# Optimization experiments

Hardware: AMD Instinct MI355X
Metric: run time of the kernel (lower is better)

The kernel has to match this reference:

```python
import jax
import jax.numpy as jnp
from jax import lax


D_MODEL = 1024
BATCH = 8
SEQ = 2048
DEPTH = 4

GRID_W = 64
CTX_LEN = 256
N_MIXERS = 3
N_HEADS = 16
N_KV_HEADS = 4
HEAD_DIM = D_MODEL // N_HEADS
Q_GROUP = N_HEADS // N_KV_HEADS
ROPE_FREQS = HEAD_DIM // 4
ROPE_THETA = 10000.0
Q_BLOCK = 128
CONV_WIDTH = 31
D_RNN = D_MODEL
N_LRU_BLOCKS = 4
LRU_BLOCK = D_RNN // N_LRU_BLOCKS
LRU_CONV_WIDTH = 4
LRU_C = 8.0
D_FF = 4 * D_MODEL
EPS = 1e-6
N_A = (DEPTH + N_MIXERS - 1) // N_MIXERS
N_B = (DEPTH + N_MIXERS - 2) // N_MIXERS
N_C = (DEPTH + N_MIXERS - 3) // N_MIXERS


F32 = jnp.float32


def _rms_f32(x, g):
    xf = x.astype(F32)
    return xf * lax.rsqrt(jnp.mean(xf * xf, axis=-1, keepdims=True) + EPS) * g.astype(F32)


def rms_norm(x, g):
    return _rms_f32(x, g).astype(x.dtype)


def layer_norm(x, g, b):
    xf = x.astype(F32)
    xc = xf - jnp.mean(xf, axis=-1, keepdims=True)
    var = jnp.mean(xc * xc, axis=-1, keepdims=True)
    return (xc * lax.rsqrt(var + EPS) * g.astype(F32) + b.astype(F32)).astype(x.dtype)


def ada_mod(cond, w, b):
    m = jax.nn.silu(cond) @ w + b
    return jnp.split(m[:, None, :], 6, axis=-1)


def modulate(h, shift, scale):
    return h * (1.0 + scale) + shift


def depthwise_conv(x, w, b, pad):
    y = lax.conv_general_dilated(x, w[:, None, :].astype(x.dtype), window_strides=(1,), padding=[pad],
                                 dimension_numbers=('NWC', 'WIO', 'NWC'), feature_group_count=x.shape[-1])
    return y + b


def axial_rope_tables(n_tokens):
    rows = n_tokens // GRID_W
    row = jnp.repeat(jnp.arange(rows, dtype=jnp.int32), GRID_W)
    col = jnp.tile(jnp.arange(GRID_W, dtype=jnp.int32), rows)
    pos = jnp.stack([row, col], axis=-1).astype(F32)
    inv = ROPE_THETA ** (-jnp.arange(ROPE_FREQS, dtype=F32) / ROPE_FREQS)
    ang = pos[:, :, None] * inv
    return jnp.cos(ang), jnp.sin(ang)


def apply_axial_rope(x, cos, sin):
    b, n, h, _ = x.shape
    xr = x.reshape(b, n, h, 2, 2, ROPE_FREQS)
    x1, x2 = xr[..., 0, :], xr[..., 1, :]
    cs, sn = cos[None, :, None], sin[None, :, None]
    out = jnp.stack([x1 * cs - x2 * sn, x1 * sn + x2 * cs], axis=-2)
    return out.reshape(b, n, h, HEAD_DIM)


def gqa_attend(q, k, v):
    b, nq = q.shape[:2]
    qg = q.reshape(b, nq, N_KV_HEADS, Q_GROUP, HEAD_DIM)
    s = jnp.einsum('bqkgd,btkd->bkgqt', qg, k) * (HEAD_DIM ** -0.5)
    p = jax.nn.softmax(s, axis=-1)
    o = jnp.einsum('bkgqt,btkd->bqkgd', p, v)
    return o.reshape(b, nq, N_HEADS * HEAD_DIM)


def attention_mixer(h_lat, h_ctx, w_qkv, q_gain, k_gain, w_o, need_ctx):
    bsz, n_lat, _ = h_lat.shape
    hq = N_HEADS * HEAD_DIM
    hkv = N_KV_HEADS * HEAD_DIM

    def heads_q(q):
        return _rms_f32(q.reshape(q.shape[0], q.shape[1], N_HEADS, HEAD_DIM), q_gain)

    def heads_kv(kv):
        k, v = kv[..., :hkv], kv[..., hkv:]
        k = _rms_f32(k.reshape(k.shape[0], k.shape[1], N_KV_HEADS, HEAD_DIM), k_gain)
        v = v.reshape(v.shape[0], v.shape[1], N_KV_HEADS, HEAD_DIM).astype(F32)
        return k, v

    qkv_l = h_lat @ w_qkv
    q_l = heads_q(qkv_l[..., :hq])
    k_l, v_l = heads_kv(qkv_l[..., hq:])
    k_c, v_c = heads_kv(h_ctx @ w_qkv[:, hq:])
    cos, sin = axial_rope_tables(n_lat)
    q_l = apply_axial_rope(q_l, cos, sin)
    k_l = apply_axial_rope(k_l, cos, sin)
    k_all = jnp.concatenate([k_c, k_l], axis=1)
    v_all = jnp.concatenate([v_c, v_l], axis=1)
    n_blk = n_lat // Q_BLOCK
    q_blk = q_l.reshape(bsz, n_blk, Q_BLOCK, N_HEADS, HEAD_DIM).transpose(1, 0, 2, 3, 4)
    o_blk = lax.map(lambda qb: gqa_attend(qb, k_all, v_all), q_blk)
    o_l = o_blk.transpose(1, 0, 2, 3).reshape(bsz, n_lat, hq).astype(h_lat.dtype)
    out_l = o_l @ w_o
    if not need_ctx:
        return out_l, None
    q_c = heads_q(h_ctx @ w_qkv[:, :hq])
    o_c = gqa_attend(q_c, k_c, v_c).astype(h_ctx.dtype)
    return out_l, o_c @ w_o


def conformer_mixer(h_lat, h_ctx, w_in, b_in, w_dw, b_dw, n_g, n_b, w_out, b_out, need_ctx):
    half = CONV_WIDTH // 2

    def conv_module(h):
        u = h @ w_in + b_in
        a, g = u[..., :D_MODEL], u[..., D_MODEL:]
        u = a * jax.nn.sigmoid(g)
        u = depthwise_conv(u, w_dw, b_dw, (half, half))
        u = jax.nn.silu(layer_norm(u, n_g, n_b))
        return u @ w_out + b_out

    out_l = conv_module(h_lat)
    if not need_ctx:
        return out_l, None
    return out_l, conv_module(h_ctx)


def _linear_combine(e1, e2):
    a1, b1 = e1
    a2, b2 = e2
    return a1 * a2, a2 * b1 + b2


def rglru_scan(u, gate_w, gate_b, lam, h0):
    bsz, n, _ = u.shape
    ub = u.reshape(bsz, n, N_LRU_BLOCKS, LRU_BLOCK)
    gates = jnp.einsum('blnd,gnde->gblne', ub, gate_w).reshape(2, bsz, n, D_RNN) + gate_b[:, None, None, :]
    gates = jax.nn.sigmoid(gates.astype(F32))
    r, i = gates[0], gates[1]
    log_a = -LRU_C * r * jax.nn.softplus(-lam.astype(F32))
    a = jnp.exp(log_a)
    mult = jnp.sqrt(-jnp.expm1(2.0 * log_a))
    if h0 is None:
        mult = mult.at[:, 0].set(1.0)
    b = mult * i * u.astype(F32)
    a_cum, b_cum = lax.associative_scan(_linear_combine, (a, b), axis=1)
    if h0 is None:
        return b_cum
    return a_cum * h0[:, None, :] + b_cum


def rglru_direction(x_c, x_l, conv_w, conv_b, gate_w, gate_b, lam):
    pad = (LRU_CONV_WIDTH - 1, 0)
    h_c = rglru_scan(depthwise_conv(x_c, conv_w, conv_b, pad), gate_w, gate_b, lam, None)
    h_l = rglru_scan(depthwise_conv(x_l, conv_w, conv_b, pad), gate_w, gate_b, lam, h_c[:, -1])
    return h_l, h_c


def recurrent_mixer(h_lat, h_ctx, w_in, conv_w, conv_b, gate_w, gate_b, lam, w_out, need_ctx):
    gx_l = h_lat @ w_in
    g_l = jax.nn.gelu(gx_l[..., :D_RNN].astype(F32))
    x_l = gx_l[..., D_RNN:]
    if need_ctx:
        gx_c = h_ctx @ w_in
        g_c = jax.nn.gelu(gx_c[..., :D_RNN].astype(F32))
        x_c = gx_c[..., D_RNN:]
    else:
        x_c = h_ctx @ w_in[:, D_RNN:]
    hf_l, hf_c = rglru_direction(x_c, x_l, conv_w[0], conv_b[0], gate_w[0], gate_b[0], lam[0])
    hb_l, hb_c = rglru_direction(x_c[:, ::-1], x_l[:, ::-1], conv_w[1], conv_b[1], gate_w[1], gate_b[1], lam[1])
    y_l = ((hf_l + hb_l[:, ::-1]) * g_l).astype(h_lat.dtype)
    out_l = y_l @ w_out
    if not need_ctx:
        return out_l, None
    y_c = ((hf_c + hb_c[:, ::-1]) * g_c).astype(h_ctx.dtype)
    return out_l, y_c @ w_out


def sq_relu_mlp(h, w1, w2):
    return jnp.square(jax.nn.relu(h @ w1)) @ w2


def setup_inputs(seed: int = 0) -> dict:
    key = jax.random.key(seed)
    ks = iter(jax.random.split(key, 40))

    def nrm(shape, s):
        return jax.random.normal(next(ks), shape, F32) * s

    def gain(shape):
        return 1.0 + nrm(shape, 0.02)

    hq = N_HEADS * HEAD_DIM
    hkv = N_KV_HEADS * HEAD_DIM
    inp = {}
    inp['x'] = nrm((BATCH, SEQ, D_MODEL), 1.0)
    inp['c'] = nrm((BATCH, D_MODEL), 1.0)
    inp['ctx'] = nrm((BATCH, CTX_LEN, D_MODEL), 1.0)
    inp['c_ctx'] = nrm((D_MODEL,), 1.0)
    inp['mod_w'] = nrm((DEPTH, D_MODEL, 6 * D_MODEL), 0.3 * D_MODEL ** -0.5)
    inp['mod_b'] = nrm((DEPTH, 6 * D_MODEL), 0.01)
    inp['norm_mix_g'] = gain((DEPTH, D_MODEL))
    inp['norm_mlp_g'] = gain((DEPTH, D_MODEL))
    inp['mlp_w1'] = nrm((DEPTH, D_MODEL, D_FF), D_MODEL ** -0.5)
    inp['mlp_w2'] = nrm((DEPTH, D_FF, D_MODEL), D_FF ** -0.5)
    inp['attn_w_qkv'] = nrm((N_A, D_MODEL, hq + 2 * hkv), D_MODEL ** -0.5)
    inp['attn_q_gain'] = gain((N_A, HEAD_DIM))
    inp['attn_k_gain'] = gain((N_A, HEAD_DIM))
    inp['attn_w_o'] = nrm((N_A, hq, D_MODEL), hq ** -0.5)
    inp['conv_w_in'] = nrm((N_B, D_MODEL, 2 * D_MODEL), D_MODEL ** -0.5)
    inp['conv_b_in'] = nrm((N_B, 2 * D_MODEL), 0.02)
    inp['conv_w_dw'] = nrm((N_B, CONV_WIDTH, D_MODEL), CONV_WIDTH ** -0.5)
    inp['conv_b_dw'] = nrm((N_B, D_MODEL), 0.02)
    inp['conv_norm_g'] = gain((N_B, D_MODEL))
    inp['conv_norm_b'] = nrm((N_B, D_MODEL), 0.02)
    inp['conv_w_out'] = nrm((N_B, D_MODEL, D_MODEL), D_MODEL ** -0.5)
    inp['conv_b_out'] = nrm((N_B, D_MODEL), 0.02)
    inp['lru_w_in'] = nrm((N_C, D_MODEL, 2 * D_RNN), D_MODEL ** -0.5)
    inp['lru_conv_w'] = nrm((N_C, 2, LRU_CONV_WIDTH, D_RNN), LRU_CONV_WIDTH ** -0.5)
    inp['lru_conv_b'] = nrm((N_C, 2, D_RNN), 0.02)
    inp['lru_gate_w'] = nrm((N_C, 2, 2, N_LRU_BLOCKS, LRU_BLOCK, LRU_BLOCK), LRU_BLOCK ** -0.5)
    inp['lru_gate_b'] = nrm((N_C, 2, 2, D_RNN), 0.02)
    a8 = jax.random.uniform(next(ks), (N_C, 2, D_RNN), F32, 0.9, 0.999)
    a0 = a8 ** (1.0 / LRU_C)
    inp['lru_lambda'] = jnp.log(a0) - jnp.log1p(-a0)
    inp['lru_w_out'] = nrm((N_C, D_RNN, D_MODEL), D_RNN ** -0.5)
    return inp


def reference(x, c, ctx, c_ctx, mod_w, mod_b, norm_mix_g, norm_mlp_g, mlp_w1, mlp_w2,
              attn_w_qkv, attn_q_gain, attn_k_gain, attn_w_o,
              conv_w_in, conv_b_in, conv_w_dw, conv_b_dw, conv_norm_g, conv_norm_b, conv_w_out, conv_b_out,
              lru_w_in, lru_conv_w, lru_conv_b, lru_gate_w, lru_gate_b, lru_lambda, lru_w_out):
    x_lat, x_ctx = x, ctx
    cond_ctx = c_ctx[None, :]
    for i in range(DEPTH):
        kind = i % N_MIXERS
        j = i // N_MIXERS
        need_ctx = i < DEPTH - 1
        sh1, sc1, g1, sh2, sc2, g2 = ada_mod(c, mod_w[i], mod_b[i])
        csh1, csc1, cg1, csh2, csc2, cg2 = ada_mod(cond_ctx, mod_w[i], mod_b[i])
        h_l = modulate(rms_norm(x_lat, norm_mix_g[i]), sh1, sc1)
        h_c = modulate(rms_norm(x_ctx, norm_mix_g[i]), csh1, csc1)
        if kind == 0:
            out_l, out_c = attention_mixer(h_l, h_c, attn_w_qkv[j], attn_q_gain[j], attn_k_gain[j],
                                           attn_w_o[j], need_ctx)
        elif kind == 1:
            out_l, out_c = conformer_mixer(h_l, h_c, conv_w_in[j], conv_b_in[j], conv_w_dw[j], conv_b_dw[j],
                                           conv_norm_g[j], conv_norm_b[j], conv_w_out[j], conv_b_out[j], need_ctx)
        else:
            out_l, out_c = recurrent_mixer(h_l, h_c, lru_w_in[j], lru_conv_w[j], lru_conv_b[j], lru_gate_w[j],
                                           lru_gate_b[j], lru_lambda[j], lru_w_out[j], need_ctx)
        x_lat = x_lat + g1 * out_l
        x_lat = x_lat + g2 * sq_relu_mlp(modulate(rms_norm(x_lat, norm_mlp_g[i]), sh2, sc2), mlp_w1[i], mlp_w2[i])
        if need_ctx:
            x_ctx = x_ctx + cg1 * out_c
            x_ctx = x_ctx + cg2 * sq_relu_mlp(modulate(rms_norm(x_ctx, norm_mlp_g[i]), csh2, csc2),
                                              mlp_w1[i], mlp_w2[i])
    return x_lat
```

## Files before the change

kernel.hip:

```cpp
#include <hip/hip_runtime.h>
#include <cstdint>
#include <cstdio>

constexpr int D = 1024, BATCH = 8, SEQ = 2048, CTXL = 256, DEPTH = 4;
constexpr int ML = BATCH * SEQ, MC = BATCH * CTXL, M = ML + MC;
constexpr int NH = 16, NKV = 4, HD = 64, TKV = CTXL + SEQ;
constexpr int DFF = 4096;
constexpr float EPS = 1e-6f;
constexpr float QSCALE = 0.125f * 1.4426950408889634f;

typedef unsigned short bf16_t;
__device__ __forceinline__ float bf2f(bf16_t v) { return __uint_as_float((unsigned)v << 16); }
__device__ __forceinline__ bf16_t f2bf(float f) { unsigned u = __float_as_uint(f); return (bf16_t)((u + 0x7fffu + ((u >> 16) & 1u)) >> 16); }

__device__ __forceinline__ int row_bidx(int r) { return r < ML ? (r >> 11) : 8; }
__device__ __forceinline__ int row_batch(int r) { return r < ML ? (r >> 11) : ((r - ML) >> 8); }
__device__ __forceinline__ int row_tok(int r) { return r < ML ? (r & 2047) : ((r - ML) & 255); }
__device__ __forceinline__ int row_len(int r) { return r < ML ? SEQ : CTXL; }
__device__ __forceinline__ int kv_row(int r) { return row_batch(r) * TKV + (r < ML ? CTXL : 0) + row_tok(r); }

constexpr size_t MiB = 1u << 20;
constexpr size_t OFF_CTL = 0, OFF_MODF = 1 * MiB, OFF_SW = 2 * MiB, OFF_GAIN = 3 * MiB, OFF_TAB = 3 * MiB + 512 * 1024, OFF_SSQ = 4 * MiB;
constexpr size_t OFF_XC = 6 * MiB, OFF_WT = 14 * MiB, OFF_XG = 102 * MiB, OFF_R1 = 138 * MiB, OFF_R2 = 174 * MiB, OFF_BIG = 210 * MiB, OFF_KV = 354 * MiB, WS_END = 372 * MiB;

struct XPtr { float* xl; float* xc; __device__ __forceinline__ float* row(int r) const { return r < ML ? xl + (size_t)r * D : xc + (size_t)(r - ML) * D; } };

__global__ void k_mod(const float* c, const float* c_ctx, const float* mod_w, const float* mod_b, float* MODF) {
    const int idx = blockIdx.x * 256 + threadIdx.x;
    const int n = idx % 6144, bi = (idx / 6144) % 9, l = idx / (6144 * 9);
    const float* cond = bi < 8 ? c + bi * D : c_ctx;
    const float* w = mod_w + (size_t)l * D * 6144 + n;
    float acc = 0.f;
    for (int k = 0; k < D; ++k) { const float x = cond[k]; const float s = x / (1.f + expf(-x)); acc += s * w[(size_t)k * 6144]; }
    MODF[idx] = acc + mod_b[l * 6144 + n];
}
__global__ void k_init(const float* x, const float* ctx, XPtr X) {
    const size_t i = (size_t)blockIdx.x * 256 + threadIdx.x;
    const size_t nl = (size_t)ML * D / 4;
    if (i < nl) ((float4*)X.xl)[i] = ((const float4*)x)[i]; else ((float4*)X.xc)[i - nl] = ((const float4*)ctx)[i - nl];
}
__device__ __forceinline__ float block_sum256(float v, float* red) {
    for (int o = 32; o > 0; o >>= 1) v += __shfl_xor(v, o);
    __syncthreads();
    if ((threadIdx.x & 63) == 0) red[threadIdx.x >> 6] = v;
    __syncthreads();
    return red[0] + red[1] + red[2] + red[3];
}
__global__ void k_normmod(XPtr X, const float* g, const float* MODF_l, int sec, float* HN) {
    __shared__ float red[4];
    const int row = blockIdx.x, tid = threadIdx.x, bi = row_bidx(row);
    const float4 v = ((const float4*)X.row(row))[tid];
    const float ss = block_sum256(v.x * v.x + v.y * v.y + v.z * v.z + v.w * v.w, red);
    const float rstd = rsqrtf(ss * (1.f / D) + EPS);
    const float4 gg = ((const float4*)g)[tid];
    const float4 sh = ((const float4*)(MODF_l + (size_t)bi * 6144 + sec * D))[tid];
    const float4 sc = ((const float4*)(MODF_l + (size_t)bi * 6144 + (sec + 1) * D))[tid];
    float4 o;
    o.x = v.x * rstd * gg.x * (1.f + sc.x) + sh.x; o.y = v.y * rstd * gg.y * (1.f + sc.y) + sh.y;
    o.z = v.z * rstd * gg.z * (1.f + sc.z) + sh.z; o.w = v.w * rstd * gg.w * (1.f + sc.w) + sh.w;
    ((float4*)(HN + (size_t)row * D))[tid] = o;
}

__device__ __forceinline__ float ldA(const float* p) { return *p; }
__device__ __forceinline__ float ldA(const bf16_t* p) { return bf2f(*p); }
template <typename AT, class EPI>
__global__ void __launch_bounds__(256) naive_gemm(const AT* A, int lda, const float* W, int ldw, int K, EPI epi) {
    __shared__ float As[16][68], Bs[16][68];
    const int tid = threadIdx.x, tx = tid & 15, ty = tid >> 4;
    const int m0 = blockIdx.y * 64, n0 = blockIdx.x * 64;
    float acc[4][4] = {};
    for (int k0 = 0; k0 < K; k0 += 16) {
        { const int r = tid >> 2, kk = (tid & 3) * 4; const AT* ap = A + (size_t)(m0 + r) * lda + k0 + kk;
#pragma unroll
          for (int i = 0; i < 4; ++i) As[kk + i][r] = ldA(ap + i); }
        { const int kk = tid >> 4, c = (tid & 15) * 4; const float4 b = *(const float4*)(W + (size_t)(k0 + kk) * ldw + n0 + c);
          Bs[kk][c] = b.x; Bs[kk][c + 1] = b.y; Bs[kk][c + 2] = b.z; Bs[kk][c + 3] = b.w; }
        __syncthreads();
#pragma unroll
        for (int kk = 0; kk < 16; ++kk) {
            float a[4], b[4];
#pragma unroll
            for (int i = 0; i < 4; ++i) { a[i] = As[kk][ty * 4 + i]; b[i] = Bs[kk][tx * 4 + i]; }
#pragma unroll
            for (int i = 0; i < 4; ++i)
#pragma unroll
                for (int j = 0; j < 4; ++j) acc[i][j] += a[i] * b[j];
        }
        __syncthreads();
    }
#pragma unroll
    for (int i = 0; i < 4; ++i)
#pragma unroll
        for (int j = 0; j < 4; ++j) epi(m0 + ty * 4 + i, n0 + tx * 4 + j, acc[i][j]);
}
struct EpiStoreF32 { float* C; int ldc; const float* bias; __device__ __forceinline__ void operator()(int r, int c, float v) const { C[(size_t)r * ldc + c] = v + (bias ? bias[c] : 0.f); } };
struct EpiStoreBf16 { bf16_t* C; int ldc; const float* bias; __device__ __forceinline__ void operator()(int r, int c, float v) const { C[(size_t)r * ldc + c] = f2bf(v + (bias ? bias[c] : 0.f)); } };
struct EpiRelu2 { bf16_t* H; __device__ __forceinline__ void operator()(int r, int c, float v) const { const float t = v > 0.f ? v : 0.f; H[(size_t)r * DFF + c] = f2bf(t * t); } };
struct EpiResid { XPtr X; const float* gate  ; const float* bias;
    __device__ __forceinline__ void operator()(int r, int c, float v) const { float* x = X.row(r) + c; *x += gate[(size_t)row_bidx(r) * 6144 + c] * (v + (bias ? bias[c] : 0.f)); } };

__global__ void k_qkv_post(const float* TMP, const float* qg, const float* kg, bf16_t* Q, bf16_t* Kb, bf16_t* Vb) {
    const int idx = blockIdx.x * 4 + (threadIdx.x >> 6), d = threadIdx.x & 63;
    const int row = idx / 24, s = idx % 24;
    float v = TMP[(size_t)row * 1536 + s * 64 + d];
    if (s < 20) {
        float ss = v * v;
        for (int o = 32; o > 0; o >>= 1) ss += __shfl_xor(ss, o);
        v = v * rsqrtf(ss * (1.f / 64.f) + EPS) * (s < 16 ? qg : kg)[d];
        const float other = __shfl_xor(v, 16);
        if (row < ML) {
            const int t = row_tok(row), a = d >> 5, f = d & 15;
            const float pos = (float)(a == 0 ? (t >> 6) : (t & 63));
            const float inv = powf(10000.f, -(float)f / 16.f), ang = pos * inv, cs = cosf(ang), sn = sinf(ang);
            v = (d & 16) ? (other * sn + v * cs) : (v * cs - other * sn);
        }
    }
    if (s < 16) Q[(size_t)row * D + s * 64 + d] = f2bf(v * QSCALE);
    else (s < 20 ? Kb : Vb)[(size_t)kv_row(row) * 256 + (s & 3) * 64 + d] = f2bf(v);
}
__global__ void __launch_bounds__(256) k_attn_naive(const bf16_t* Q, const bf16_t* Kb, const bf16_t* Vb, bf16_t* O, int nrows) {
    const int idx = blockIdx.x * 256 + threadIdx.x;
    const int h = idx / nrows, row = idx % nrows;
    const int b = row_batch(row), nk = row < ML ? TKV : CTXL, kvh = h >> 2;
    float q[64], o[64];
#pragma unroll
    for (int d = 0; d < 64; ++d) { q[d] = bf2f(Q[(size_t)row * D + h * 64 + d]); o[d] = 0.f; }
    float m = -1e30f, l = 0.f;
    for (int j = 0; j < nk; ++j) {
        const bf16_t* kp = Kb + (size_t)(b * TKV + j) * 256 + kvh * 64;
        const bf16_t* vp = Vb + (size_t)(b * TKV + j) * 256 + kvh * 64;
        float s = 0.f;
#pragma unroll
        for (int d = 0; d < 64; ++d) s += q[d] * bf2f(kp[d]);
        const float mn = fmaxf(m, s), corr = exp2f(m - mn), p = exp2f(s - mn);
        l = l * corr + p; m = mn;
#pragma unroll
        for (int d = 0; d < 64; ++d) o[d] = o[d] * corr + p * bf2f(vp[d]);
    }
    const float il = 1.f / l;
#pragma unroll
    for (int d = 0; d < 64; ++d) O[(size_t)row * D + h * 64 + d] = f2bf(o[d] * il);
}
__global__ void k_glu_post(const float* TMP, bf16_t* U) {
    const size_t i = (size_t)blockIdx.x * 256 + threadIdx.x;
    const size_t row = i / D; const int c = (int)(i % D);
    const float a = TMP[row * 2048 + c], g = TMP[row * 2048 + 1024 + c];
    U[i] = f2bf(a / (1.f + expf(-g)));
}
__global__ void k_conv31_naive(const bf16_t* U, const float* w_dw, const float* b_dw, const float* n_g, const float* n_b, bf16_t* Y) {
    __shared__ float red[4];
    const int row = blockIdx.x, tid = threadIdx.x, c0 = tid * 4;
    const int t = row_tok(row), L = row_len(row), base = row - t;
    float v[4];
#pragma unroll
    for (int i = 0; i < 4; ++i) v[i] = b_dw[c0 + i];
    for (int k = 0; k < 31; ++k) { const int tt = t + k - 15; if (tt < 0 || tt >= L) continue;
        const bf16_t* u = U + (size_t)(base + tt) * D + c0;
#pragma unroll
        for (int i = 0; i < 4; ++i) v[i] += w_dw[k * D + c0 + i] * bf2f(u[i]); }
    const float mean = block_sum256(v[0] + v[1] + v[2] + v[3], red) * (1.f / D);
    float q = 0.f;
#pragma unroll
    for (int i = 0; i < 4; ++i) { v[i] -= mean; q += v[i] * v[i]; }
    const float rstd = rsqrtf(block_sum256(q, red) * (1.f / D) + EPS);
#pragma unroll
    for (int i = 0; i < 4; ++i) { const float y = v[i] * rstd * n_g[c0 + i] + n_b[c0 + i]; Y[(size_t)row * D + c0 + i] = f2bf(y / (1.f + expf(-y))); }
}
__global__ void k_lruin_post(const float* TMP, bf16_t* G, bf16_t* XB) {
    const size_t i = (size_t)blockIdx.x * 256 + threadIdx.x;
    const size_t row = i / D; const int c = (int)(i % D);
    const float x = TMP[row * 2048 + c];
    G[i] = f2bf(0.5f * x * (1.f + tanhf(0.7978845608028654f * (x + 0.044715f * x * x * x))));
    XB[i] = f2bf(TMP[row * 2048 + 1024 + c]);
}
__global__ void k_conv4_naive(const bf16_t* XB, const float* cw  , const float* cb, int dir, bf16_t* U) {
    const size_t i = (size_t)blockIdx.x * 256 + threadIdx.x;
    const int row = (int)(i / D), c = (int)(i % D);
    const int t = row_tok(row), L = row_len(row), base = row - t;
    float v = cb[c];
#pragma unroll
    for (int k = 0; k < 4; ++k) { const int tt = dir == 0 ? t + k - 3 : t + 3 - k; if (tt >= 0 && tt < L) v += cw[k * D + c] * bf2f(XB[(size_t)(base + tt) * D + c]); }
    U[i] = f2bf(v);
}
__global__ void k_scan_naive(const bf16_t* GT, const bf16_t* U, const float* lam  , int dir, bf16_t* HF, const bf16_t* G, bf16_t* Y) {
    const int idx = blockIdx.x * 256 + threadIdx.x, b = idx >> 10, c = idx & 1023;
    const float sp = log1pf(expf(-lam[c]));
    float h = 0.f;
    for (int s = 0; s < TKV; ++s) {
        int row;
        if (s < CTXL) row = ML + b * CTXL + (dir == 0 ? s : CTXL - 1 - s); else row = b * SEQ + (dir == 0 ? s - CTXL : SEQ - 1 - (s - CTXL));
        const size_t o = (size_t)row * D + c;
        const float r = 1.f / (1.f + expf(-bf2f(GT[o]))), ig = 1.f / (1.f + expf(-bf2f(GT[(size_t)M * D + o])));
        const float la = -8.f * r * sp, a = expf(la);
        float mult = sqrtf(-expm1f(2.f * la)); if (s == 0) mult = 1.f;
        h = a * h + mult * ig * bf2f(U[o]);
        if (dir == 0) HF[o] = f2bf(h); else Y[o] = f2bf((bf2f(HF[o]) + h) * bf2f(G[o]));
    }
}

#define LAS __attribute__((address_space(3)))
#define GAS __attribute__((address_space(1)))
typedef short bf16x8 __attribute__((ext_vector_type(8)));
typedef float f32x4 __attribute__((ext_vector_type(4)));
typedef float f32x2 __attribute__((ext_vector_type(2)));
typedef unsigned u32x4 __attribute__((ext_vector_type(4)));
typedef unsigned u32x2 __attribute__((ext_vector_type(2)));
#ifndef MK_AFFINE
#define MK_AFFINE 1
#endif
#ifndef MK_CHAIN
#define MK_CHAIN 1
#endif
constexpr int NWAVES = 8, NTHR = 512;
constexpr int RING_BYTES = 131072, LDSCTL_OFF = 139264, LDS_BYTES = 143360;

constexpr size_t WT_W1 = 0, WT_W2 = WT_W1 + (size_t)4 * D * DFF, WT_QKV = WT_W2 + (size_t)4 * D * DFF, WT_WO = WT_QKV + (size_t)2 * D * 1536,
                 WT_CIN = WT_WO + (size_t)2 * D * D, WT_COUT = WT_CIN + (size_t)D * 2048, WT_LIN = WT_COUT + (size_t)D * D, WT_LOUT = WT_LIN + (size_t)D * 2048, WT_END = WT_LOUT + (size_t)D * D;
static_assert(WT_END * 2 <= 88 * MiB, "weight copies fit their region");
constexpr int SW_MLP = 0, SW_QKV = SW_MLP + 4 * 9 * DFF, SW_CIN = SW_QKV + 2 * 9 * 1536, SW_LIN = SW_CIN + 9 * 2048, SW_END = SW_LIN + 9 * 2048;
static_assert(SW_END * 4 <= (int)MiB, "SW fits");
constexpr size_t OFF_MODP = OFF_BIG;
constexpr size_t OFF_ROPE = OFF_TAB, OFF_SP = OFF_TAB + 16384;

__device__ __forceinline__ unsigned cvt_pk_bf16(float lo, float hi) { f32x2 v = {lo, hi}; typedef __bf16 bf16x2_t __attribute__((ext_vector_type(2))); bf16x2_t b = __builtin_convertvector(v, bf16x2_t); return __builtin_bit_cast(unsigned, b); }
__device__ __forceinline__ float shx(float v, int mask, int lane) { return __builtin_bit_cast(float, __builtin_amdgcn_ds_bpermute((lane ^ mask) << 2, __builtin_bit_cast(int, v))); }
__device__ __forceinline__ float wave_sum(float v, int lane) {
#pragma unroll
    for (int o = 1; o < 64; o <<= 1) v += shx(v, o, lane);
    return v;
}
__device__ __forceinline__ float fast_sigmoid(float x) { return __builtin_amdgcn_rcpf(1.f + __builtin_amdgcn_exp2f(-1.4426950408889634f * x)); }

#define XB_TMO      128
#define XB_XCNT(j)  (256  + 64 * (j))
#define XB_XSUB(j)  (1280 + 64 * (j))
#define XB_XGEN(j)  (2304 + 64 * (j))
#define XB_TOP      3328
#define XB_TOPGEN   3392
#define XB_LSUB(j)  (3456 + 64 * (j))
#define XB_LGEN(j)  (4480 + 64 * (j))
#define XCD_BAR_WORDS 5504
#define XB_SPIN_CAP (1u << 18)
__device__ __forceinline__ unsigned xb_ld(unsigned* p)              { return __hip_atomic_load(p, __ATOMIC_RELAXED, __HIP_MEMORY_SCOPE_AGENT); }
__device__ __forceinline__ unsigned xb_add(unsigned* p, unsigned v) { return __hip_atomic_fetch_add(p, v, __ATOMIC_RELAXED, __HIP_MEMORY_SCOPE_AGENT); }
__device__ __forceinline__ unsigned xb_xcc_id() { return (unsigned)__builtin_amdgcn_s_getreg((3 << 11) | 20) & 0xFu; }
#define XB_SPIN(cond, bar) do { unsigned _sp = 0; while (cond) { __builtin_amdgcn_s_sleep(1); \
    if ((++_sp & 255u) == 0u) { if (xb_ld(&(bar)[XB_TMO])) break; if (_sp > XB_SPIN_CAP) { atomicAdd(&(bar)[XB_TMO], 1u); break; } } } } while (0)
struct XcdBarrier { unsigned* bar; unsigned x; volatile LAS unsigned* st; };
__device__ __forceinline__ XcdBarrier xcd_barrier_post(unsigned* bar, volatile LAS unsigned* st) {
    XcdBarrier b; b.bar = bar; b.x = xb_xcc_id(); b.st = st;
    if (threadIdx.x == 0) st[4] = xb_add(&bar[XB_XCNT(b.x)], 1u);
    return b;
}
__device__ __forceinline__ void xcd_barrier_complete(unsigned* bar, unsigned x, unsigned& nloc, unsigned& nx) {
    const unsigned G = gridDim.x * gridDim.y * gridDim.z;
    unsigned sum, cnt, mine, sp = 0u;
    for (;;) {
        sum = 0u; cnt = 0u; mine = 0u;
#pragma unroll
        for (unsigned j = 0; j < 16; ++j) { const unsigned c = xb_ld(&bar[XB_XCNT(j)]); sum += c; cnt += (c > 0u) ? 1u : 0u; mine = (j == x) ? c : mine; }
        if (sum == G) break;
        __builtin_amdgcn_s_sleep(1);
        if ((++sp & 255u) == 0u) { if (xb_ld(&bar[XB_TMO])) break; if (sp > XB_SPIN_CAP) { atomicAdd(&bar[XB_TMO], 1u); break; } }
    }
    nloc = mine > 0u ? mine : 1u; nx = cnt > 0u ? cnt : 1u;
}
__device__ __forceinline__ void xcd_barrier(const XcdBarrier& b, const int tid) {
    asm volatile("s_waitcnt vmcnt(0)" ::: "memory");
    __syncthreads();
    if (tid == 0) {
        unsigned* bar; { unsigned long long bp = (unsigned long long)b.bar; asm volatile("" : "+s"(bp)); bar = (unsigned*)(GAS unsigned*)bp; }
        __builtin_amdgcn_s_waitcnt(0);
        unsigned nloc = b.st[0], nx = b.st[1];
        if (nloc == 0u) { xcd_barrier_complete(bar, b.x, nloc, nx); b.st[0] = nloc; b.st[1] = nx; }
        const unsigned old = xb_add(&bar[XB_XSUB(b.x)], 1u);
        const unsigned gen = old / nloc;
        if (old + 1u == (gen + 1u) * nloc) {
            __builtin_amdgcn_fence(__ATOMIC_RELEASE, "agent");
            asm volatile("s_waitcnt vmcnt(0)" ::: "memory");
            const unsigned og = xb_add(&bar[XB_TOP], 1u);
            const unsigned tg = og / nx;
            if (og + 1u == (tg + 1u) * nx) xb_add(&bar[XB_TOPGEN], 1u);
            else XB_SPIN(xb_ld(&bar[XB_TOPGEN]) == tg, bar);
            __builtin_amdgcn_fence(__ATOMIC_ACQUIRE, "agent");
            xb_add(&bar[XB_XGEN(b.x)], 1u);
            asm volatile("s_waitcnt vmcnt(0)" ::: "memory");
        } else {
            XB_SPIN(xb_ld(&bar[XB_XGEN(b.x)]) == gen, bar);
            __builtin_amdgcn_fence(__ATOMIC_ACQUIRE, "agent");
            asm volatile("s_waitcnt vmcnt(0)" ::: "memory");
        }
    }
    __syncthreads();
}

__device__ __forceinline__ void xcd_local_barrier(const XcdBarrier& b, const int tid) {
    asm volatile("s_waitcnt vmcnt(0)" ::: "memory");
    __syncthreads();
    if (tid == 0) {
        unsigned* bar; { unsigned long long bp = (unsigned long long)b.bar; asm volatile("" : "+s"(bp)); bar = (unsigned*)(GAS unsigned*)bp; }
        __builtin_amdgcn_s_waitcnt(0);
        const unsigned nloc = b.st[0];
        const unsigned old = xb_add(&bar[XB_LSUB(b.x)], 1u);
        const unsigned gen = old / nloc;
        if (old + 1u == (gen + 1u) * nloc) xb_add(&bar[XB_LGEN(b.x)], 1u);
        else XB_SPIN(xb_ld(&bar[XB_LGEN(b.x)]) == gen, bar);
        asm volatile("s_waitcnt vmcnt(0)\n\tbuffer_inv sc0\n\ts_waitcnt vmcnt(0)" ::: "memory");
    }
    __syncthreads();
}

template <typename T> __device__ __forceinline__ T ldu(const void* ubase, unsigned voff) { return *(const T*)((const char*)ubase + voff); }
template <typename T> __device__ __forceinline__ void stu(void* ubase, unsigned voff, T v) { *(T*)((char*)ubase + voff) = v; }
template <typename T> __device__ __forceinline__ T ldu_nt(const void* ubase, unsigned voff) { return __builtin_nontemporal_load((const T*)((const char*)ubase + voff)); }
namespace pg8 {
constexpr int BM = 256, BK = 64, HALF = 128, HTB = HALF * BK * 2, NXCD = 8, WGM = 8;
__device__ __forceinline__ int lds_byte(int r, int c) { const int st = (r >> 4) * 2 + (c >> 5), rr = r & 15, cc = c & 31, ob = rr * 64 + cc * 2; return st * 1024 + (ob ^ (((ob >> 9) & 1) << 5)); }
__device__ __forceinline__ void stage_rc(int b, int& R, int& C) { const int st = b / 1024, sb = b % 1024, swz = sb ^ (((sb >> 9) & 1) << 5); R = (st >> 1) * 16 + swz / 64; C = (st & 1) * 32 + (swz % 64) / 2; }
__device__ __forceinline__ int perm32(int rho) { const int n = rho >> 4, i = rho & 15; return 8 * (i >> 2) + 4 * n + (i & 3); }
__device__ __forceinline__ int qkvmap(int R) { const int w = R >> 5, rho = R & 31, n = rho >> 4, i = rho & 15, fq = i >> 2, j = i & 3; return 64 * w + 32 * (fq >> 1) + 8 * (fq & 1) + 4 * n + j; }

struct Unit { int pm, pn; };
struct Sched {
    int nM0, nN0, pm00, pn00, nM1, nN1, pm01, pn01, G, c;
    int aff, xx, xr, xn, nctx;
    __device__ __forceinline__ bool next(int i, Unit& u) const {
        if (aff) { const int L = i * xn + xr, nl = 8 * nN0;
            if (L < nl) { u.pm = 8 * xx + L / nN0; u.pn = L % nN0; return true; }
            if (L < nl + nctx) { u.pm = 64 + xx; u.pn = (nctx == nN0 ? 0 : pn01) + (L - nl); return true; }
            return false; }
        int L = i * G + c; bool s = false;
        const int n0 = nM0 * nN0;
        if (L >= n0) { L -= n0; s = true; if (L >= nM1 * nN1) return false; }
        const int nm = s ? nM1 : nM0, nn = s ? nN1 : nN0, nwg = nm * nn;
        int wgid = L; { const int q = nwg / NXCD, r = nwg % NXCD, xcd = wgid % NXCD, off = wgid / NXCD; wgid = (xcd < r ? xcd * (q + 1) : r * (q + 1) + (xcd - r) * q) + off; }
        const int nig = WGM * nn, gid = wgid / nig, fm = gid * WGM, gsz = (nm - fm) < WGM ? (nm - fm) : WGM;
        u.pm = (s ? pm01 : pm00) + fm + ((wgid % nig) % gsz); u.pn = (s ? pn01 : pn00) + (wgid % nig) / gsz; return true;
    }
};
struct Gemm { const bf16_t* A; const bf16_t* Bt; int K; long tstepB, hstepB; int bmap; };

enum { EK_MLP1 = 1, EK_RES = 2, EK_GLU = 3, EK_LRUIN = 4, EK_QKV = 5 };
struct Epi {
    int kind;
    const float* ssq;
    const float* sw;
    int N;
    bf16_t* o0; bf16_t* o1; bf16_t* o2;
    float* xl; float* xc;
    const float* xrl; const float* xrc;
    const float* gate;
    const float* bias;
    const float* gain;
    bf16_t* xg; float* ssq_out;
    const float* qg; const float* kg; const float* rope;
};

__device__ __forceinline__ void st_tile64(LAS unsigned char* sc, int lane, int fr, int fq, const u32x4& w, void* ubase, unsigned pitch) {
    *(LAS u32x4*)(sc + fr * 64 + ((fq ^ ((fr >> 1) & 3)) * 16)) = w;
    const u32x4 t = *(const LAS u32x4*)(sc + (lane >> 2) * 64 + (((lane & 3) ^ ((lane >> 3) & 3)) * 16));
    stu<u32x4>(ubase, (unsigned)(lane >> 2) * pitch + (unsigned)(lane & 3) * 16u, t);
}
template <int KIND>
__device__ __forceinline__ void epilogue(LAS unsigned char* lds, const Epi& E, f32x4 (&acc)[2][2][4][2], const Unit& u, int wr, int wc, int fr, int fq) {
    const int bi = u.pm < 64 ? (u.pm >> 3) : 8;
    const int rbase = u.pm * BM + wr * 64 + fr, lane = (fq << 4) | fr;
    LAS unsigned char* const scA = lds + 3 * HTB + (wr * 4 + wc) * 1024; LAS unsigned char* const scB = scA + 8192;
    const int rowu = u.pm * BM + wr * 64;
    float rsall[2][4];
    if constexpr (KIND != EK_RES) {
        f32x4 pp[2][4];
#pragma unroll
        for (int ai = 0; ai < 2; ++ai)
#pragma unroll
            for (int m = 0; m < 4; ++m) pp[ai][m] = __builtin_nontemporal_load((const f32x4*)(E.ssq + (size_t)(rbase + ai * HALF + m * 16) * 16 + 4 * fq));
#pragma unroll
        for (int ai = 0; ai < 2; ++ai)
#pragma unroll
            for (int m = 0; m < 4; ++m) { float sq = (pp[ai][m][0] + pp[ai][m][1]) + (pp[ai][m][2] + pp[ai][m][3]); sq += shx(sq, 16, lane); sq += shx(sq, 32, lane); rsall[ai][m] = rsqrtf(sq * (1.f / D) + EPS); }
    }
    if constexpr (KIND == EK_MLP1) {
        const int c0 = u.pn * BM + wc * 32 + 8 * fq;
        f32x4 sw[2][2];
#pragma unroll
        for (int bj = 0; bj < 2; ++bj)
#pragma unroll
            for (int n = 0; n < 2; ++n) sw[bj][n] = *(const f32x4*)(E.sw + (size_t)bi * E.N + c0 + bj * HALF + 4 * n);
#pragma unroll
        for (int ai = 0; ai < 2; ++ai)
#pragma unroll
            for (int m = 0; m < 4; ++m) { const int r = rbase + ai * HALF + m * 16; const float rs = rsall[ai][m];
                bf16_t* rowu_p = E.o0 + (size_t)(rowu + ai * HALF + m * 16) * DFF + u.pn * BM + wc * 32; (void)r;
#pragma unroll
                for (int bj = 0; bj < 2; ++bj) { f32x4 v0 = acc[ai][bj][m][0] * rs + sw[bj][0], v1 = acc[ai][bj][m][1] * rs + sw[bj][1];
#pragma unroll
                    for (int j = 0; j < 4; ++j) { const float a = fmaxf(v0[j], 0.f), b = fmaxf(v1[j], 0.f); v0[j] = a * a; v1[j] = b * b; }
                    u32x4 w; w.x = cvt_pk_bf16(v0[0], v0[1]); w.y = cvt_pk_bf16(v0[2], v0[3]); w.z = cvt_pk_bf16(v1[0], v1[1]); w.w = cvt_pk_bf16(v1[2], v1[3]);
                    st_tile64(bj ? scB : scA, lane, fr, fq, w, rowu_p + bj * HALF, DFF * 2u); } }
    } else if constexpr (KIND == EK_RES) {
        const int trow = u.pm * BM + wr * 64 - (u.pm < 64 ? 0 : ML);
        const int cw = u.pn * BM + wc * 32;
        const float* xr_u = (u.pm < 64 ? E.xrl : E.xrc) + (size_t)trow * D + cw;
        float* xw_u = (u.pm < 64 ? E.xl : E.xc) + (size_t)trow * D + cw;
        bf16_t* xg_u = E.xg + (size_t)(u.pm * BM + wr * 64) * D + cw;
        const unsigned vo4 = (unsigned)(fr * D + 8 * fq) * 4u;
        const int wid_ = wr * 4 + wc;
        LAS unsigned char* sx_w = lds + 3 * HTB + wid_ * 1024 + (fr >> 3) * 8192 + (fr & 7) * 128;
        const int pw0 = ((2 * fq) ^ (fr & 7)) * 16, pw1 = ((2 * fq + 1) ^ (fr & 7)) * 16;
        const LAS unsigned char* sx_r = lds + 3 * HTB + wid_ * 1024 + (lane >> 3) * 128 + (((lane & 7) ^ (lane >> 3)) * 16);
        const unsigned vsx = (unsigned)((lane >> 3) * D + (lane & 7) * 4) * 4u;
        LAS unsigned char* sg_w = lds + RING_BYTES + wid_ * 1024 + fr * 64 + ((fq ^ ((fr >> 1) & 3)) * 16);
        const LAS unsigned char* sg_r = lds + RING_BYTES + wid_ * 1024 + (lane >> 2) * 64 + (((lane & 3) ^ ((lane >> 3) & 3)) * 16);
        const unsigned vsg = (unsigned)((lane >> 2) * D + (lane & 3) * 8) * 2u;
        float qs[8];
#pragma unroll
        for (int g8 = 0; g8 < 8; ++g8) qs[g8] = 0.f;
#pragma unroll
        for (int bj = 0; bj < 2; ++bj) {
            const int c = cw + bj * HALF + 8 * fq;
            const f32x4 gt0 = *(const f32x4*)(E.gate + (size_t)bi * 6144 + c), gt1 = *(const f32x4*)(E.gate + (size_t)bi * 6144 + c + 4);
            const f32x4 bs0 = E.bias ? *(const f32x4*)(E.bias + c) : (f32x4){0.f, 0.f, 0.f, 0.f}, bs1 = E.bias ? *(const f32x4*)(E.bias + c + 4) : (f32x4){0.f, 0.f, 0.f, 0.f};
            const f32x4 gn0 = E.gain ? *(const f32x4*)(E.gain + (size_t)bi * D + c) : (f32x4){0.f, 0.f, 0.f, 0.f}, gn1 = E.gain ? *(const f32x4*)(E.gain + (size_t)bi * D + c + 4) : (f32x4){0.f, 0.f, 0.f, 0.f};
#define RES_ROW(g8_) (((g8_) >> 2) * HALF + ((g8_) & 3) * 16)
            f32x4 xr[4][2];
#pragma unroll
            for (int g8 = 0; g8 < 4; ++g8) { const float* q_ = xr_u + (size_t)RES_ROW(g8) * D + bj * HALF; xr[g8][0] = ldu_nt<f32x4>(q_, vo4); xr[g8][1] = ldu_nt<f32x4>(q_ + 4, vo4); }
#pragma unroll
            for (int g8 = 0; g8 < 8; ++g8) { const int ai = g8 >> 2, m = g8 & 3;
                const f32x4 xc0 = xr[g8 & 3][0], xc1 = xr[g8 & 3][1];
                if (g8 < 4) { const float* q_ = xr_u + (size_t)RES_ROW(g8 + 4) * D + bj * HALF; xr[g8 & 3][0] = ldu_nt<f32x4>(q_, vo4); xr[g8 & 3][1] = ldu_nt<f32x4>(q_ + 4, vo4); }
                const f32x4 x0 = xc0 + gt0 * (acc[ai][bj][m][0] + bs0), x1 = xc1 + gt1 * (acc[ai][bj][m][1] + bs1);
                float* w_ = xw_u + (size_t)RES_ROW(g8) * D + bj * HALF;
                *(LAS f32x4*)(sx_w + pw0) = x0; *(LAS f32x4*)(sx_w + pw1) = x1;
                { const f32x4 t0 = *(const LAS f32x4*)sx_r, t1 = *(const LAS f32x4*)(sx_r + 8192); stu<f32x4>(w_, vsx, t0); stu<f32x4>(w_ + 8 * D, vsx, t1); }
                if (E.gain) {
                    qs[g8] += (x0[0] * x0[0] + x0[1] * x0[1]) + (x0[2] * x0[2] + x0[3] * x0[3]) + (x1[0] * x1[0] + x1[1] * x1[1]) + (x1[2] * x1[2] + x1[3] * x1[3]);
                    const f32x4 y0 = x0 * gn0, y1 = x1 * gn1;
                    u32x4 w; w.x = cvt_pk_bf16(y0[0], y0[1]); w.y = cvt_pk_bf16(y0[2], y0[3]); w.z = cvt_pk_bf16(y1[0], y1[1]); w.w = cvt_pk_bf16(y1[2], y1[3]);
                    *(LAS u32x4*)sg_w = w;
                    { const u32x4 tw = *(const LAS u32x4*)sg_r; stu<u32x4>(xg_u + (size_t)RES_ROW(g8) * D + bj * HALF, vsg, tw); } } }
        }
        if (E.gain) {
            float* sq_u = E.ssq_out + (size_t)(u.pm * BM + wr * 64) * 16 + 4 * u.pn + wc;
#pragma unroll
            for (int g8 = 0; g8 < 8; ++g8) { float q = qs[g8]; q += shx(q, 16, lane); q += shx(q, 32, lane);
                if (fq == 0) stu<float>(sq_u + (size_t)RES_ROW(g8) * 16, (unsigned)fr * 64u, q); }
        }
#undef RES_ROW
    } else if constexpr (KIND == EK_GLU) {
        const int c0 = u.pn * HALF + wc * 32 + 8 * fq;
        f32x4 sw[2][2];
#pragma unroll
        for (int bj = 0; bj < 2; ++bj)
#pragma unroll
            for (int n = 0; n < 2; ++n) sw[bj][n] = *(const f32x4*)(E.sw + (size_t)bi * E.N + bj * D + c0 + 4 * n);
#pragma unroll
        for (int ai = 0; ai < 2; ++ai)
#pragma unroll
            for (int m = 0; m < 4; ++m) { const int r = rbase + ai * HALF + m * 16; const float rs = rsall[ai][m];
                f32x4 a0 = acc[ai][0][m][0] * rs + sw[0][0], a1 = acc[ai][0][m][1] * rs + sw[0][1], g0 = acc[ai][1][m][0] * rs + sw[1][0], g1 = acc[ai][1][m][1] * rs + sw[1][1];
#pragma unroll
                for (int j = 0; j < 4; ++j) { a0[j] *= fast_sigmoid(g0[j]); a1[j] *= fast_sigmoid(g1[j]); }
                u32x4 w; w.x = cvt_pk_bf16(a0[0], a0[1]); w.y = cvt_pk_bf16(a0[2], a0[3]); w.z = cvt_pk_bf16(a1[0], a1[1]); w.w = cvt_pk_bf16(a1[2], a1[3]);
                *(u32x4*)(E.o0 + (size_t)r * D + c0) = w; }
    } else if constexpr (KIND == EK_LRUIN) {
        const int c0 = u.pn * BM + wc * 32 + 8 * fq;
        f32x4 sw[2][2];
#pragma unroll
        for (int bj = 0; bj < 2; ++bj)
#pragma unroll
            for (int n = 0; n < 2; ++n) sw[bj][n] = *(const f32x4*)(E.sw + (size_t)bi * E.N + c0 + bj * HALF + 4 * n);
        const bool isg = u.pn < 4;
        bf16_t* ob = isg ? E.o0 + c0 : E.o1 + (c0 - D);
#pragma unroll
        for (int ai = 0; ai < 2; ++ai)
#pragma unroll
            for (int m = 0; m < 4; ++m) { const int r = rbase + ai * HALF + m * 16; const float rs = rsall[ai][m];
#pragma unroll
                for (int bj = 0; bj < 2; ++bj) { f32x4 v0 = acc[ai][bj][m][0] * rs + sw[bj][0], v1 = acc[ai][bj][m][1] * rs + sw[bj][1];
                    if (isg) {
#pragma unroll
                        for (int j = 0; j < 4; ++j) { const float x = v0[j], y = v1[j];
                            v0[j] = x * fast_sigmoid(1.5957691216057308f * (x + 0.044715f * x * x * x)); v1[j] = y * fast_sigmoid(1.5957691216057308f * (y + 0.044715f * y * y * y)); } }
                    u32x4 w; w.x = cvt_pk_bf16(v0[0], v0[1]); w.y = cvt_pk_bf16(v0[2], v0[3]); w.z = cvt_pk_bf16(v1[0], v1[1]); w.w = cvt_pk_bf16(v1[2], v1[3]);
                    *(u32x4*)(ob + (size_t)r * D + bj * HALF) = w; } }
    } else {
        const int a = fq >> 1, f0 = 8 * (fq & 1), d0 = 32 * a + f0;
        const int colh = u.pn * BM + wc * 64;
        f32x4 sw[2][2], gg[2][2];
        const float* gsrc = u.pn < 4 ? E.qg : E.kg;
#pragma unroll
        for (int bj = 0; bj < 2; ++bj)
#pragma unroll
            for (int n = 0; n < 2; ++n) { sw[bj][n] = *(const f32x4*)(E.sw + (size_t)bi * E.N + colh + d0 + 16 * bj + 4 * n); gg[bj][n] = *(const f32x4*)(gsrc + d0 + 16 * bj + 4 * n); }
        const bool lat = u.pm < 64;
        const float osc = u.pn < 4 ? QSCALE : 1.f;
#pragma unroll
        for (int ai = 0; ai < 2; ++ai)
#pragma unroll
            for (int m = 0; m < 4; ++m) { const int r = rbase + ai * HALF + m * 16; const float rs = rsall[ai][m];
                f32x4 x1[2], x2[2];
#pragma unroll
                for (int n = 0; n < 2; ++n) { x1[n] = acc[ai][0][m][n] * rs + sw[0][n]; x2[n] = acc[ai][1][m][n] * rs + sw[1][n]; }
                if (u.pn < 5) {
                    float q = 0.f;
#pragma unroll
                    for (int n = 0; n < 2; ++n)
#pragma unroll
                        for (int j = 0; j < 4; ++j) q += x1[n][j] * x1[n][j] + x2[n][j] * x2[n][j];
                    q += shx(q, 16, lane); q += shx(q, 32, lane);
                    const float hr = rsqrtf(q * (1.f / 64.f) + EPS) * osc;
#pragma unroll
                    for (int n = 0; n < 2; ++n) { x1[n] = x1[n] * gg[0][n] * hr; x2[n] = x2[n] * gg[1][n] * hr; }
                    if (lat) {
                        const int t = r & 2047, pos = a == 0 ? (t >> 6) : (t & 63);
#pragma unroll
                        for (int n = 0; n < 2; ++n) { const f32x4 cs = *(const f32x4*)(E.rope + pos * 16 + f0 + 4 * n), sn = *(const f32x4*)(E.rope + 1024 + pos * 16 + f0 + 4 * n);
                            const f32x4 y1 = x1[n] * cs - x2[n] * sn, y2 = x1[n] * sn + x2[n] * cs; x1[n] = y1; x2[n] = y2; }
                    }
                }
                u32x4 w1, w2; w1.x = cvt_pk_bf16(x1[0][0], x1[0][1]); w1.y = cvt_pk_bf16(x1[0][2], x1[0][3]); w1.z = cvt_pk_bf16(x1[1][0], x1[1][1]); w1.w = cvt_pk_bf16(x1[1][2], x1[1][3]);
                w2.x = cvt_pk_bf16(x2[0][0], x2[0][1]); w2.y = cvt_pk_bf16(x2[0][2], x2[0][3]); w2.z = cvt_pk_bf16(x2[1][0], x2[1][1]); w2.w = cvt_pk_bf16(x2[1][2], x2[1][3]);
                bf16_t* op;
                if (u.pn < 4) op = E.o0 + (size_t)r * D + colh + d0;
                else { const int kvr = lat ? (r >> 11) * TKV + CTXL + (r & 2047) : ((r - ML) >> 8) * TKV + ((r - ML) & 255); op = (u.pn == 4 ? E.o1 : E.o2) + (size_t)kvr * 256 + wc * 64 + d0; }
                *(u32x4*)op = w1; *(u32x4*)(op + 16) = w2; }
    }
}

template <int KIND>
__device__ __forceinline__ void gemm_phase(LAS unsigned char* lds, const int tid, const Gemm g, const Sched S, const Epi E) {
    const int wid = __builtin_amdgcn_readfirstlane(tid >> 6), lane = tid & 63, wr = wid >> 2, wc = wid & 3, fr = lane & 15, fq = lane >> 4;
    const int K = g.K, nt = K / BK;
    unsigned voffA[2], voffB[2];
#pragma unroll
    for (int i = 0; i < 2; ++i) { int R, C; stage_rc(tid * 16 + i * 8192, R, C); const int Rb = g.bmap == 0 ? ((R & ~31) + perm32(R & 31)) : qkvmap(R);
        voffA[i] = (unsigned)(R * K + C) * 2u; voffB[i] = (unsigned)(Rb * K + C) * 2u; }
    const size_t kstep = (size_t)(BK * 2);
    const size_t hstepA = (size_t)HALF * K * 2, tstepA = 2 * hstepA;
    const size_t hstepB = (size_t)g.hstepB, tstepB = (size_t)g.tstepB;
    const unsigned ldsw = (unsigned)wid * 1024u;
    const int aoff = lds_byte(wr * 64 + fr, fq * 8), boff = lds_byte(wc * 32 + fr, fq * 8);
#define PG8_SA(b, h) (((b) * 2 + (h)) * HTB)
#define PG8_SB(b, h) ((4 + (b) * 2 + (h)) * HTB)
#define PG8_STAGE(bufoff, gbase, voff) do { _Pragma("unroll") for (int _i = 0; _i < 2; ++_i) \
        __builtin_amdgcn_global_load_lds((const unsigned*)((const char*)(gbase) + (voff)[_i]), (LAS unsigned*)(lds + (bufoff) + ldsw + _i * 8192), 16, 0, 0); } while (0)
#define PG8_LDA(dst, b, h) do { _Pragma("unroll") for (int m = 0; m < 4; ++m) _Pragma("unroll") for (int k = 0; k < 2; ++k) dst[m][k] = *(const LAS bf16x8*)(lds + PG8_SA(b, h) + aoff + m * 2048 + k * 1024); } while (0)
#define PG8_LDB(dst, b, h) do { _Pragma("unroll") for (int n = 0; n < 2; ++n) _Pragma("unroll") for (int k = 0; k < 2; ++k) dst[n][k] = *(const LAS bf16x8*)(lds + PG8_SB(b, h) + boff + n * 2048 + k * 1024); } while (0)
#define PG8_MMA(ai, bj, At, Bt) do { __builtin_amdgcn_s_setprio(1); _Pragma("unroll") for (int m = 0; m < 4; ++m) _Pragma("unroll") for (int n = 0; n < 2; ++n) _Pragma("unroll") for (int k = 0; k < 2; ++k) \
        acc[ai][bj][m][n] = __builtin_amdgcn_mfma_f32_16x16x32_bf16(Bt[n][k], At[m][k], acc[ai][bj][m][n], 0, 0, 0); __builtin_amdgcn_s_setprio(0); } while (0)
#define PG8_WAIT_V(n) asm volatile("s_waitcnt vmcnt(" #n ")" ::: "memory")
#define PG8_WAIT_L(n) asm volatile("s_waitcnt lgkmcnt(" #n ")" ::: "memory")
#define PG8_BAR __builtin_amdgcn_s_barrier()
#define PG8_SCHED __builtin_amdgcn_sched_barrier(0)
    Unit cur, nxt; int ui = 0;
    if (!S.next(0, cur)) return;
    f32x4 acc[2][2][4][2];
#pragma unroll
    for (int a = 0; a < 2; ++a)
#pragma unroll
        for (int b = 0; b < 2; ++b)
#pragma unroll
            for (int m = 0; m < 4; ++m)
#pragma unroll
                for (int n = 0; n < 2; ++n) acc[a][b][m][n] = (f32x4){0.f, 0.f, 0.f, 0.f};
    bf16x8 At[4][2], B0[2][2], B1[2][2];
    const char* cA = (const char*)g.A + (size_t)cur.pm * tstepA; const char* cB = (const char*)g.Bt + (size_t)cur.pn * tstepB;
    PG8_STAGE(PG8_SB(0, 0), cB, voffB); PG8_STAGE(PG8_SB(0, 1), cB + hstepB, voffB); PG8_STAGE(PG8_SA(0, 0), cA, voffA); PG8_STAGE(PG8_SA(0, 1), cA + hstepA, voffA);
    if (wr == 1) PG8_BAR;
    PG8_WAIT_V(2); PG8_BAR;
    PG8_STAGE(PG8_SB(1, 0), cB + kstep, voffB); PG8_STAGE(PG8_SA(1, 0), cA + kstep, voffA); PG8_STAGE(PG8_SB(1, 1), cB + hstepB + kstep, voffB);
    PG8_WAIT_V(6); PG8_BAR;
    for (;;) {
        const bool has_next = S.next(ui + 1, nxt);
        const char* nA = has_next ? (const char*)g.A + (size_t)nxt.pm * tstepA : cA; const char* nB = has_next ? (const char*)g.Bt + (size_t)nxt.pn * tstepB : cB;
        for (int t = 0; t < nt; t += 2) {
            const bool last = (t == nt - 2);
            const char* a1 = cA + (size_t)(t + 1) * kstep;
            const char* a2 = last ? nA : cA + (size_t)(t + 2) * kstep; const char* b2 = last ? nB : cB + (size_t)(t + 2) * kstep;
            const char* a3 = a2 + kstep; const char* b3 = b2 + kstep;
            PG8_LDB(B0, 0, 0); PG8_LDB(B1, 0, 1); PG8_SCHED; PG8_LDA(At, 0, 0); PG8_STAGE(PG8_SA(1, 1), a1 + hstepA, voffA);
            PG8_WAIT_V(8); PG8_WAIT_L(0); PG8_BAR; PG8_MMA(0, 0, At, B0); PG8_MMA(0, 1, At, B1); PG8_BAR; PG8_SCHED;
            PG8_LDA(At, 0, 1); PG8_STAGE(PG8_SB(0, 0), b2, voffB); PG8_STAGE(PG8_SB(0, 1), b2 + hstepB, voffB); PG8_STAGE(PG8_SA(0, 0), a2, voffA);
            PG8_WAIT_V(8); PG8_WAIT_L(0); PG8_BAR; PG8_MMA(1, 0, At, B0); PG8_MMA(1, 1, At, B1); PG8_BAR; PG8_SCHED;
            PG8_LDB(B0, 1, 0); PG8_LDB(B1, 1, 1); PG8_SCHED; PG8_LDA(At, 1, 0); PG8_STAGE(PG8_SA(0, 1), a2 + hstepA, voffA);
            PG8_WAIT_V(8); PG8_WAIT_L(0); PG8_BAR; PG8_MMA(0, 0, At, B0); PG8_MMA(0, 1, At, B1); PG8_BAR; PG8_SCHED;
            PG8_LDA(At, 1, 1); PG8_STAGE(PG8_SB(1, 0), b3, voffB); PG8_STAGE(PG8_SB(1, 1), b3 + hstepB, voffB); PG8_STAGE(PG8_SA(1, 0), a3, voffA);
            PG8_WAIT_V(8); PG8_WAIT_L(0); PG8_BAR; PG8_MMA(1, 0, At, B0); PG8_MMA(1, 1, At, B1); PG8_BAR; PG8_SCHED;
        }
        if (wr == 0) PG8_BAR;
        epilogue<KIND>(lds, E, acc, cur, wr, wc, fr, fq);
        if (!has_next) break;
#pragma unroll
        for (int a = 0; a < 2; ++a)
#pragma unroll
            for (int b = 0; b < 2; ++b)
#pragma unroll
                for (int m = 0; m < 4; ++m)
#pragma unroll
                    for (int n = 0; n < 2; ++n) acc[a][b][m][n] = (f32x4){0.f, 0.f, 0.f, 0.f};
        cur = nxt; cA = nA; cB = nB; ++ui;
        if (wr == 1) PG8_BAR;
    }
    PG8_WAIT_V(0);
    PG8_BAR;
#undef PG8_SA
#undef PG8_SB
#undef PG8_STAGE
#undef PG8_LDA
#undef PG8_LDB
#undef PG8_MMA
#undef PG8_WAIT_V
#undef PG8_WAIT_L
#undef PG8_BAR
#undef PG8_SCHED
}
}


namespace attn_body {
using bf16=unsigned short;
using bf16x8=__attribute__((ext_vector_type(8)))short;
using s16x4=__attribute__((ext_vector_type(4)))short;
using f32x16=__attribute__((ext_vector_type(16)))float;
using u32x4=__attribute__((ext_vector_type(4)))unsigned;
constexpr int D=64,QP=1024,KP=256;
constexpr int NW=8,QBLK=32,QB=QBLK*NW,KVBLK=64;
__device__ __forceinline__ int crow(int r,int hi){return (r&3)+8*(r>>2)+4*hi;}
#define SBAR() __builtin_amdgcn_sched_barrier(0)
constexpr int NSLOT=3, SLOTB=8192;
constexpr int LDS_K=0, LDS_V=NSLOT*SLOTB, LDS_WS=2*NSLOT*SLOTB, LDS_OST=LDS_WS+NW*64*4, LDS_BYTES=LDS_OST+NW*4096;
constexpr float C2=0.125f*1.4426950408889634f;
__device__ __forceinline__ void glds16(const void*gsrc,unsigned lds_dst){unsigned keep;
  asm volatile("s_mov_b32 %0, m0\n\ts_mov_b32 m0, %2\n\ts_nop 0\n\tglobal_load_lds_dwordx4 %1, off\n\ts_mov_b32 m0, %0":"=&s"(keep):"v"(gsrc),"s"(lds_dst):"memory");}
__device__ __forceinline__ float max3f(float a,float b,float c){float r;asm("v_max3_f32 %0, %1, %2, %3":"=v"(r):"v"(a),"v"(b),"v"(c));return r;}
__device__ __forceinline__ float max2f(float a,float b){float r;asm("v_max_f32_e32 %0, %1, %2":"=v"(r):"v"(a),"v"(b));return r;}
__device__ __forceinline__ float fadd_s(float a,float b){float r;asm("v_add_f32_e32 %0, %1, %2":"=v"(r):"v"(a),"v"(b));return r;}
__device__ __forceinline__ float fsub_s(float a,float b){float r;asm("v_sub_f32_e32 %0, %1, %2":"=v"(r):"v"(a),"v"(b));return r;}
typedef float f32x2_t __attribute__((ext_vector_type(2))); typedef __bf16 bf16x2_t __attribute__((ext_vector_type(2)));
__device__ __forceinline__ unsigned cvtpk_s(float lo,float hi){f32x2_t v={lo,hi};bf16x2_t b=__builtin_convertvector(v,bf16x2_t);return __builtin_bit_cast(unsigned,b);}
#define WAIT_BAR(N) asm volatile("s_waitcnt vmcnt(" #N ") lgkmcnt(0)\n\ts_barrier":::"memory")

__device__ __forceinline__ void qkt(f32x16&p0,f32x16&p1,const char*Kslot,const bf16x8*qr,const f32x16&negm,int r32,int hi){
  const char*kb=Kslot+hi*1024+r32*16;
  #pragma unroll
  for(int d0=0;d0<4;++d0){
    const bf16x8 b0=*reinterpret_cast<const bf16x8*>(kb+d0*2048);
    const bf16x8 b1=*reinterpret_cast<const bf16x8*>(kb+d0*2048+512);
    if(d0==0){p0=__builtin_amdgcn_mfma_f32_32x32x16_bf16(b0,qr[0],negm,0,0,0);p1=__builtin_amdgcn_mfma_f32_32x32x16_bf16(b1,qr[0],negm,0,0,0);}
    else{p0=__builtin_amdgcn_mfma_f32_32x32x16_bf16(b0,qr[d0],p0,0,0,0);p1=__builtin_amdgcn_mfma_f32_32x32x16_bf16(b1,qr[d0],p1,0,0,0);}}
}
typedef __attribute__((address_space(3))) const char* lds_cptr;
typedef short v4i16_t __attribute__((ext_vector_type(4)));
__device__ __forceinline__ void kload8(bf16x8*kf,lds_cptr kp){
  kf[0]=*(const __attribute__((address_space(3))) bf16x8*)(kp);      kf[1]=*(const __attribute__((address_space(3))) bf16x8*)(kp+512);
  kf[2]=*(const __attribute__((address_space(3))) bf16x8*)(kp+2048); kf[3]=*(const __attribute__((address_space(3))) bf16x8*)(kp+2560);
  kf[4]=*(const __attribute__((address_space(3))) bf16x8*)(kp+4096); kf[5]=*(const __attribute__((address_space(3))) bf16x8*)(kp+4608);
  kf[6]=*(const __attribute__((address_space(3))) bf16x8*)(kp+6144); kf[7]=*(const __attribute__((address_space(3))) bf16x8*)(kp+6656);
}
__device__ __forceinline__ void kload2(bf16x8*kf,lds_cptr kp,int j){ kf[2*j]=*(const __attribute__((address_space(3))) bf16x8*)(kp+j*2048); kf[2*j+1]=*(const __attribute__((address_space(3))) bf16x8*)(kp+j*2048+512); }
__device__ __forceinline__ s16x4 vtr(lds_cptr p){ return __builtin_bit_cast(s16x4,__builtin_amdgcn_ds_read_tr16_b64_v4i16((__attribute__((address_space(3))) v4i16_t*)p)); }
__device__ __forceinline__ float rowmax(const f32x16&p0,const f32x16&p1){
  float a=max3f(p0[0],p0[1],p1[0]),b=max3f(p0[2],p0[3],p1[1]);a=max3f(a,p1[2],p1[3]);
  #pragma unroll
  for(int r=4;r<16;r+=4){a=max3f(a,p0[r],p0[r+1]);b=max3f(b,p0[r+2],p0[r+3]);a=max3f(a,p1[r],p1[r+1]);b=max3f(b,p1[r+2],p1[r+3]);}
  const float m=max2f(a,b);
  auto rr=__builtin_amdgcn_permlane32_swap(__float_as_uint(m),__float_as_uint(m),false,false);
  return max2f(__uint_as_float(rr[0]),__uint_as_float(rr[1]));
}
__device__ __forceinline__ void pv(f32x16*o,int vb,bf16x8 pa0,bf16x8 pa1,bf16x8 pa2,bf16x8 pa3){
  #pragma unroll
  for(int d0=0;d0<2;++d0){s16x4 lo[4],hi[4];
    #pragma unroll
    for(int ks=0;ks<4;++ks){
      asm volatile("ds_read_b64_tr_b16 %0,%1 offset:%c2":"=&v"(lo[ks]):"v"(vb),"i"(d0*4096+ks*1024):"memory");
      asm volatile("ds_read_b64_tr_b16 %0,%1 offset:%c2":"=&v"(hi[ks]):"v"(vb),"i"(d0*4096+ks*1024+512):"memory");}
    asm volatile("s_waitcnt lgkmcnt(0)":::"memory");SBAR();
    #define PK(k) (bf16x8){lo[k][0],lo[k][1],lo[k][2],lo[k][3],hi[k][0],hi[k][1],hi[k][2],hi[k][3]}
    o[d0]=__builtin_amdgcn_mfma_f32_32x32x16_bf16(pa0,PK(0),o[d0],0,0,0);
    o[d0]=__builtin_amdgcn_mfma_f32_32x32x16_bf16(pa1,PK(1),o[d0],0,0,0);
    o[d0]=__builtin_amdgcn_mfma_f32_32x32x16_bf16(pa2,PK(2),o[d0],0,0,0);
    o[d0]=__builtin_amdgcn_mfma_f32_32x32x16_bf16(pa3,PK(3),o[d0],0,0,0);
    #undef PK
  }
}

#ifndef ATTN_STORE16
#define ATTN_STORE16(p,v) (*(u32x4*)(p)=(v))
#endif
template<int THRL,bool NOMAX> __device__ __forceinline__ void attn_unit(const int tid,long qrow0,int h,long kvrow0,const int NT,const bf16*Q,const bf16*__restrict__ K,const bf16*__restrict__ V,bf16*O,char*shm){
  const int lane=tid&63,r32=lane&31,hi=lane>>5; const int wid=__builtin_amdgcn_readfirstlane(tid>>6);
  const bf16*Qw=Q+(qrow0+wid*QBLK)*QP+h*D;
  const bf16*Kh=K+kvrow0*KP+(h>>2)*D,*Vh=V+kvrow0*KP+(h>>2)*D;
  const unsigned lds0=(unsigned)(uintptr_t)shm;
  float*wsf=(float*)(shm+LDS_WS)+wid*64;
  const bf16*ksrc=Kh+(long)lane*KP+wid*8;
  const bf16*vsrc=Vh+(long)(16*(wid&3)+(lane>>2))*KP+(wid>>2)*32+(lane&3)*8;
  const unsigned kdst=lds0+LDS_K+wid*1024, vdst=lds0+LDS_V+wid*1024;
  #define DMA_K(t,slot) glds16(ksrc+(long)(t)*KVBLK*KP,(unsigned)__builtin_amdgcn_readfirstlane(kdst+(slot)))
  #define DMA_V(t,slot) glds16(vsrc+(long)(t)*KVBLK*KP,(unsigned)__builtin_amdgcn_readfirstlane(vdst+(slot)))
  const int vb0=(int)(lds0+LDS_V)+((lane>>4)&1)*32+(lane&3)*8+(4*hi+((lane&15)>>2))*64;
  const char*Kbase=shm+LDS_K; bf16x8 kf[8];
  const lds_cptr shm3=(lds_cptr)shm; const lds_cptr kp0=shm3+LDS_K+hi*1024+r32*16; const lds_cptr vp0=shm3+LDS_V+((lane>>4)&1)*32+(lane&3)*8+(4*hi+((lane&15)>>2))*64;
  DMA_K(0,0);DMA_V(0,0);DMA_K(1,SLOTB);
  bf16x8 qr[4];
  #pragma unroll
  for(int d0=0;d0<4;++d0)qr[d0]=*reinterpret_cast<const bf16x8*>(&Qw[(long)r32*QP+d0*16+hi*8]);
  float mhat=0.f,l_reg=0.f;f32x16 o[2];o[0]=f32x16{};o[1]=f32x16{};const f32x16 negm=f32x16{};
  #define CMASK(P0,P1,t) do{}while(0)
  bool resc=false;
  #define START(P0,P1) do{ if constexpr(!NOMAX){ const float rm=rowmax(P0,P1); resc=false; \
    { const float dl=rm; mhat=fadd_s(mhat,dl); \
      _Pragma("unroll") for(int r=0;r<16;++r){P0[r]=fsub_s(P0[r],dl);P1[r]=fsub_s(P1[r],dl);} \
      } } \
    _Pragma("unroll") for(int r=0;r<16;++r)P0[r]=__builtin_amdgcn_exp2f(P0[r]); }while(0)
  #define RESC() do{ if constexpr(!NOMAX){ if(resc){ asm volatile("s_waitcnt lgkmcnt(0)":::"memory"); \
      _Pragma("unroll") for(int d_=0;d_<2;++d_) _Pragma("unroll") for(int r=0;r<16;++r)o[d_][r]*=wsf[crow(r,hi)]; } } }while(0)
  f32x16 pA0,pA1,pB0,pB1;
  int sl_prev=0,sl_cur=0,sl_next=SLOTB;
  #define ROT() do{sl_prev=sl_cur;sl_cur=sl_next;sl_next=(sl_next==(NSLOT-1)*SLOTB)?0:sl_next+SLOTB;}while(0)
  DMA_K(2,2*SLOTB);
  WAIT_BAR(3);
  qkt(pA0,pA1,Kbase,qr,negm,r32,hi);asm volatile("s_nop 15\n\ts_nop 7":"+v"(pA0),"+v"(pA1));CMASK(pA0,pA1,0);
  START(pA0,pA1);
  _Pragma("unroll") for(int r=0;r<16;++r)pA1[r]=__builtin_amdgcn_exp2f(pA1[r]);
  WAIT_BAR(0);
  DMA_K(3,0);DMA_V(1,SLOTB);
  ROT();
  kload8(kf,kp0+sl_cur);
  WAIT_BAR(2);
  s16x4 vlo[8],vhi[8]; u32x4 pw0,pw1,pw2,pw3;
  #define PKW(P,B) cvtpk_s(P[B],P[B+1])
  #define PAF(k) __builtin_bit_cast(bf16x8,pw##k)
  #define VFR(i) (bf16x8){vlo[i][0],vlo[i][1],vlo[i][2],vlo[i][3],vhi[i][0],vhi[i][1],vhi[i][2],vhi[i][3]}
  #define PIN(x) asm volatile("":"+v"(x))
  #define MX3(a,b,c) __builtin_fmaxf(__builtin_fmaxf((a),(b)),(c))
  #define GAPA(MF,A0,A1,A2,A3,W0,W1,PW) do{ MF; sacc+=A0; sacc+=A1; sacc+=A2; sacc+=A3; PIN(sacc); W0; W1; PIN(PW); SBAR(); }while(0)
  #define EX(v) __builtin_amdgcn_exp2f(v)
  #define GAPB(MF,X,B) do{ MF; X[B]=EX(X[B]); X[B+1]=EX(X[B+1]); X[B+2]=EX(X[B+2]); X[B+3]=EX(X[B+3]); PIN(X); SBAR(); }while(0)
  #define VRD(i) do{ vlo[i]=vtr(vp_+(((i)>>2)*4096+((i)&3)*1024)); vhi[i]=vtr(vp_+(((i)>>2)*4096+((i)&3)*1024+512)); }while(0)
  #define KRD(G,j) do{ if(G){ kload2(kf,kp0+sl_next,j); SBAR(); } }while(0)
  #define STEP(C0,C1,P0,P1,t,GK,GV,GL) do{ SBAR(); \
    const lds_cptr vp_=vp0+sl_prev; \
    VRD(0); SBAR(); float sacc=(P0[0]+P0[1]); \
    GAPA(C0=__builtin_amdgcn_mfma_f32_32x32x16_bf16(kf[0],qr[0],negm,0,0,0), P0[2],P0[3],P0[4],P0[5],     pw0[0]=PKW(P0,0), pw0[1]=PKW(P0,2), pw0); \
    VRD(4); SBAR(); GAPA(C1=__builtin_amdgcn_mfma_f32_32x32x16_bf16(kf[1],qr[0],negm,0,0,0), P0[6],P0[7],P0[8],P0[9],     pw0[2]=PKW(P0,4), pw0[3]=PKW(P0,6), pw0); \
    VRD(1); SBAR(); GAPA(C0=__builtin_amdgcn_mfma_f32_32x32x16_bf16(kf[2],qr[1],C0,0,0,0),   P0[10],P0[11],P0[12],P0[13], pw1[0]=PKW(P0,8), pw1[1]=PKW(P0,10), pw1); \
    VRD(5); SBAR(); GAPA(C1=__builtin_amdgcn_mfma_f32_32x32x16_bf16(kf[3],qr[1],C1,0,0,0),   P0[14],P0[15],P1[0],P1[1],   pw1[2]=PKW(P0,12),pw1[3]=PKW(P0,14), pw1); \
    VRD(2); SBAR(); GAPA(C0=__builtin_amdgcn_mfma_f32_32x32x16_bf16(kf[4],qr[2],C0,0,0,0),   P1[2],P1[3],P1[4],P1[5],     pw2[0]=PKW(P1,0), pw2[1]=PKW(P1,2), pw2); \
    VRD(6); SBAR(); GAPA(C1=__builtin_amdgcn_mfma_f32_32x32x16_bf16(kf[5],qr[2],C1,0,0,0),   P1[6],P1[7],P1[8],P1[9],     pw2[2]=PKW(P1,4), pw2[3]=PKW(P1,6), pw2); \
    VRD(3); SBAR(); GAPA(C0=__builtin_amdgcn_mfma_f32_32x32x16_bf16(kf[6],qr[3],C0,0,0,0),   P1[10],P1[11],P1[12],P1[13], pw3[0]=PKW(P1,8), pw3[1]=PKW(P1,10), pw3); \
    VRD(7); SBAR(); GAPA(C1=__builtin_amdgcn_mfma_f32_32x32x16_bf16(kf[7],qr[3],C1,0,0,0),   P1[14],P1[15],0.f,0.f,       pw3[2]=PKW(P1,12),pw3[3]=PKW(P1,14), pw3); \
    l_reg+=sacc; \
    if(GK){DMA_K((t)+3,sl_cur);} if(GV){DMA_V((t)+1,sl_next);} \
    CMASK(C0,C1,t); \
    if constexpr(!NOMAX){ _Pragma("unroll") for(int r=0;r<16;++r){C0[r]-=mhat;C1[r]-=mhat;} \
    { float a=MX3(C0[0],C0[1],C1[0]),b=MX3(C0[2],C0[3],C1[1]); a=MX3(a,C1[2],C1[3]); \
      _Pragma("unroll") for(int r=4;r<16;r+=4){a=MX3(a,C0[r],C0[r+1]);b=MX3(b,C0[r+2],C0[r+3]);a=MX3(a,C1[r],C1[r+1]);b=MX3(b,C1[r+2],C1[r+3]);} \
      float rm=__builtin_fmaxf(a,b); { auto rr=__builtin_amdgcn_permlane32_swap(__float_as_uint(rm),__float_as_uint(rm),false,false); rm=__builtin_fmaxf(__uint_as_float(rr[0]),__uint_as_float(rr[1])); } \
      resc=false; \
      if(__builtin_expect(__any(rm>(float)THRL),0)){ const float dl=__builtin_fmaxf(rm,0.f); mhat+=dl; \
        _Pragma("unroll") for(int r=0;r<16;++r){C0[r]-=dl;C1[r]-=dl;} \
        const float f=__builtin_amdgcn_exp2f(-dl); l_reg*=f; if(hi==0)wsf[r32]=f; resc=true; } } } \
    SBAR(); \
    GAPB(o[0]=__builtin_amdgcn_mfma_f32_32x32x16_bf16(PAF(0),VFR(0),o[0],0,0,0), C0,0); \
    GAPB(o[1]=__builtin_amdgcn_mfma_f32_32x32x16_bf16(PAF(0),VFR(4),o[1],0,0,0), C0,4); \
    KRD(GL,0); GAPB(o[0]=__builtin_amdgcn_mfma_f32_32x32x16_bf16(PAF(1),VFR(1),o[0],0,0,0), C0,8); \
    KRD(GL,1); GAPB(o[1]=__builtin_amdgcn_mfma_f32_32x32x16_bf16(PAF(1),VFR(5),o[1],0,0,0), C0,12); \
    KRD(GL,2); GAPB(o[0]=__builtin_amdgcn_mfma_f32_32x32x16_bf16(PAF(2),VFR(2),o[0],0,0,0), C1,0); \
    KRD(GL,3); GAPB(o[1]=__builtin_amdgcn_mfma_f32_32x32x16_bf16(PAF(2),VFR(6),o[1],0,0,0), C1,4); \
    GAPB(o[0]=__builtin_amdgcn_mfma_f32_32x32x16_bf16(PAF(3),VFR(3),o[0],0,0,0), C1,8); \
    GAPB(o[1]=__builtin_amdgcn_mfma_f32_32x32x16_bf16(PAF(3),VFR(7),o[1],0,0,0), C1,12); \
    }while(0)
  int t=1;
  for(;t+5<NT;t+=2){
    STEP(pB0,pB1,pA0,pA1,t,true,true,true);     WAIT_BAR(2); RESC(); ROT();
    STEP(pA0,pA1,pB0,pB1,t+1,true,true,true);   WAIT_BAR(2); RESC(); ROT();
  }
  #undef CMASK
  #define CMASK(P0,P1,t) do{}while(0)
  #define ENDW(tt) do{ if((tt)+3<NT){WAIT_BAR(2);} else if((tt)+2<NT){WAIT_BAR(1);} else {WAIT_BAR(0);} }while(0)
  for(;t+1<NT;t+=2){
    STEP(pB0,pB1,pA0,pA1,t,(t+3<NT),(t+1<NT),(t+1<NT));       ENDW(t);   RESC(); ROT();
    STEP(pA0,pA1,pB0,pB1,t+1,(t+4<NT),(t+2<NT),(t+2<NT));     ENDW(t+1); RESC(); ROT();
  }
  STEP(pB0,pB1,pA0,pA1,NT-1,false,false,false); RESC();
  { float sacc=pB0[0]+pB0[1]; _Pragma("unroll") for(int r=2;r<16;++r)sacc+=pB0[r]; _Pragma("unroll") for(int r=0;r<16;++r)sacc+=pB1[r]; l_reg+=sacc;
    pw0=(u32x4){PKW(pB0,0),PKW(pB0,2),PKW(pB0,4),PKW(pB0,6)};pw1=(u32x4){PKW(pB0,8),PKW(pB0,10),PKW(pB0,12),PKW(pB0,14)};pw2=(u32x4){PKW(pB1,0),PKW(pB1,2),PKW(pB1,4),PKW(pB1,6)};pw3=(u32x4){PKW(pB1,8),PKW(pB1,10),PKW(pB1,12),PKW(pB1,14)};
    SBAR(); pv(o,vb0+sl_cur,PAF(0),PAF(1),PAF(2),PAF(3)); }
  #undef PKW
  #undef PAF
  #undef VFR
  #undef PIN
  #undef MX3
  #undef GAPA
  #undef GAPB
  #undef EX
  #undef VRD
  #undef KRD
  #undef STEP
  #undef ENDW
  {auto rr=__builtin_amdgcn_permlane32_swap(__float_as_uint(l_reg),__float_as_uint(l_reg),false,false);l_reg=__uint_as_float(rr[0])+__uint_as_float(rr[1]);}
  if(hi==0)wsf[32+r32]=l_reg;asm volatile("s_waitcnt lgkmcnt(0)":::"memory");
  float rli[16];
  #pragma unroll
  for(int r=0;r<16;++r)rli[r]=__builtin_amdgcn_rcpf(wsf[32+crow(r,hi)]);
  bf16*Ow=O+(qrow0+wid*QBLK)*QP+h*D;
  { bf16*stg=(bf16*)(shm+LDS_OST)+wid*2048;
    #pragma unroll
    for(int r=0;r<16;++r){const int orow=crow(r,hi);
      #pragma unroll
      for(int d0=0;d0<2;++d0)stg[orow*64+d0*32+r32]=f2bf(o[d0][r]*rli[r]);}
    asm volatile("s_waitcnt lgkmcnt(0)":::"memory");
    #pragma unroll
    for(int i=0;i<4;++i){const int row=i*8+(lane>>3),ch=lane&7; const u32x4 v=*(const u32x4*)(stg+row*64+ch*8); ATTN_STORE16(Ow+(long)row*QP+ch*8,v);} }
  asm volatile("s_waitcnt lgkmcnt(0)\n\ts_barrier":::"memory");
  #undef DMA_K
  #undef DMA_V
  #undef CMASK
  #undef START
  #undef RESC
  #undef ROT
}
constexpr int ATTN_LDS_BYTES=LDS_BYTES;
#undef SBAR
#undef WAIT_BAR
}

struct Args { const float* in[29]; float* out; unsigned char* ws; int ph_lo, ph_hi; };
typedef const __attribute__((address_space(4))) struct Args* KArgs;
struct Frame {
    LAS unsigned char* lds; float* out; unsigned char* ws; KArgs ka;
    int tid, lane, wave, vcu, G, bx;
    int aff, xx, xr, xn;
};
#define IN(k) ((const float*)(GAS const float*)(F.ka->in[k]))
__device__ __forceinline__ int tid_now(int wave) { unsigned z = 0u; asm volatile("" : "+s"(z)); return (wave << 6) | (int)__builtin_amdgcn_mbcnt_hi(~0u, __builtin_amdgcn_mbcnt_lo(~0u, z)); }
__device__ __forceinline__ float modv(const Args& A, const Frame& F, int l, int bi, int n) {
    const float* P = (const float*)(F.ws + OFF_MODP); const int i = (l * 9 + bi) * 6144 + n;
    return P[i] + P[4 * 9 * 6144 + i] + IN(5)[l * 6144 + n];
}
__device__ __forceinline__ void transpose_item(const float* W, int K, int N, bf16_t* WT, LAS float* scr, int item, int lane) {
    const int nblk = N / 64, kb = item / nblk, nb = item % nblk, k0 = 64 * kb, n0 = 64 * nb;
#pragma unroll 16
    for (int i = 0; i < 64; ++i) scr[i * 65 + lane] = W[(size_t)(k0 + i) * N + n0 + lane];
    asm volatile("s_waitcnt lgkmcnt(0)" ::: "memory");
    const int c = lane & 7;
#pragma unroll
    for (int jj = 0; jj < 8; ++jj) { const int n = (lane >> 3) + 8 * jj; const LAS float* s = scr + (8 * c) * 65 + n;
        u32x4 o; o.x = cvt_pk_bf16(s[0], s[65]); o.y = cvt_pk_bf16(s[2 * 65], s[3 * 65]); o.z = cvt_pk_bf16(s[4 * 65], s[5 * 65]); o.w = cvt_pk_bf16(s[6 * 65], s[7 * 65]);
        *(u32x4*)(WT + (size_t)(n0 + n) * K + k0 + 8 * c) = o; }
    asm volatile("s_waitcnt lgkmcnt(0)" ::: "memory");
}
__device__ __forceinline__ void phase_pro0(const Args& A, Frame& F) {
    const float* c = IN(1); const float* c_ctx = IN(3); const float* mod_w = IN(4);
    {
        LAS float* scond = (LAS float*)F.lds;
        LAS float* red = (LAS float*)(F.lds + 9 * 512 * 4);
        float* MODP = (float*)(F.ws + OFF_MODP);
        for (int u = F.bx; u < 4 * 48 * 2; u += F.G) {
            const int kh = u & 1, cc = (u >> 1) % 48, l = (u >> 1) / 48, n0 = 128 * cc;
            __syncthreads();
            for (int i = F.tid; i < 9 * 512; i += NTHR) { const int bi = i >> 9, k = i & 511; const float x = bi < 8 ? c[bi * D + kh * 512 + k] : c_ctx[kh * 512 + k]; scond[i] = x / (1.f + expf(-x)); }
            __syncthreads();
            float a0[9], a1[9];
#pragma unroll
            for (int b = 0; b < 9; ++b) { a0[b] = 0.f; a1[b] = 0.f; }
            const float* wp = mod_w + ((size_t)l * D + kh * 512 + F.wave * 64) * 6144 + n0 + 2 * F.lane;
#pragma unroll 8
            for (int kk = 0; kk < 64; ++kk) { const f32x2 w = *(const f32x2*)(wp + (size_t)kk * 6144);
#pragma unroll
                for (int b = 0; b < 9; ++b) { const float s = scond[b * 512 + F.wave * 64 + kk]; a0[b] += s * w.x; a1[b] += s * w.y; } }
#pragma unroll
            for (int b = 0; b < 9; ++b) { red[(F.wave * 9 + b) * 128 + 2 * F.lane] = a0[b]; red[(F.wave * 9 + b) * 128 + 2 * F.lane + 1] = a1[b]; }
            __syncthreads();
            for (int i = F.tid; i < 9 * 128; i += NTHR) { const int b = i >> 7, col = i & 127; float s = 0.f;
#pragma unroll
                for (int w = 0; w < 8; ++w) s += red[(w * 9 + b) * 128 + col];
                MODP[(size_t)kh * 4 * 9 * 6144 + (l * 9 + b) * 6144 + n0 + col] = s; }
        }
        __syncthreads();
    }
    {
        float* rope = (float*)(F.ws + OFF_ROPE); float* sp = (float*)(F.ws + OFF_SP);
        const int gt = F.bx * NTHR + F.tid;
        if (gt < 1024) { const int pos = gt >> 4, f = gt & 15; const float inv = powf(10000.f, -(float)f / 16.f), ang = (float)pos * inv; rope[gt] = cosf(ang); rope[1024 + gt] = sinf(ang); }
        else if (gt < 1024 + 2048) { const int i = gt - 1024; sp[i] = log1pf(expf(-IN(27)[i])); }
    }
    {
        LAS float* scr = (LAS float*)(F.lds + F.wave * 16640);
        bf16_t* WT = (bf16_t*)(F.ws + OFF_WT);
        const int gw = F.vcu * NWAVES + F.wave, NGW = F.G * NWAVES;
        constexpr int I_W1 = 16 * 64, I_W2 = 64 * 16, I_QKV = 16 * 24, I_SQ = 16 * 16, I_2K = 16 * 32;
        constexpr int NITEMS = 4 * I_W1 + 4 * I_W2 + 2 * I_QKV + 2 * I_SQ + I_2K + I_SQ + I_2K + I_SQ;
        for (int it = gw; it < NITEMS; it += NGW) {
            int r = it;
            if (r < 4 * I_W1) { const int l = r / I_W1; transpose_item(IN(8) + (size_t)l * D * DFF, D, DFF, WT + WT_W1 + (size_t)l * D * DFF, scr, r % I_W1, F.lane); continue; } r -= 4 * I_W1;
            if (r < 4 * I_W2) { const int l = r / I_W2; transpose_item(IN(9) + (size_t)l * D * DFF, DFF, D, WT + WT_W2 + (size_t)l * D * DFF, scr, r % I_W2, F.lane); continue; } r -= 4 * I_W2;
            if (r < 2 * I_QKV) { const int j = r / I_QKV; transpose_item(IN(10) + (size_t)j * D * 1536, D, 1536, WT + WT_QKV + (size_t)j * D * 1536, scr, r % I_QKV, F.lane); continue; } r -= 2 * I_QKV;
            if (r < 2 * I_SQ) { const int j = r / I_SQ; transpose_item(IN(13) + (size_t)j * D * D, D, D, WT + WT_WO + (size_t)j * D * D, scr, r % I_SQ, F.lane); continue; } r -= 2 * I_SQ;
            if (r < I_2K) { transpose_item(IN(14), D, 2048, WT + WT_CIN, scr, r, F.lane); continue; } r -= I_2K;
            if (r < I_SQ) { transpose_item(IN(20), D, D, WT + WT_COUT, scr, r, F.lane); continue; } r -= I_SQ;
            if (r < I_2K) { transpose_item(IN(22), D, 2048, WT + WT_LIN, scr, r, F.lane); continue; } r -= I_2K;
            transpose_item(IN(28), D, D, WT + WT_LOUT, scr, r, F.lane);
        }
    }
}
__device__ __forceinline__ void phase_pro1(const Args& A, Frame& F) {
    {
        float* MODF = (float*)(F.ws + OFF_MODF); float* GAIN = (float*)(F.ws + OFF_GAIN);
        const int NT1 = 4 * 9 * 6144, NT2 = 4 * 2 * 9 * 1024;
        for (int i = F.bx * NTHR + F.tid; i < NT1 + NT2; i += F.G * NTHR) {
            if (i < NT1) { const int n = i % 6144, bi = (i / 6144) % 9, l = i / (6144 * 9); MODF[i] = modv(A, F, l, bi, n); }
            else { const int e = i - NT1, k = e & 1023, bi = (e >> 10) % 9, w = (e / 9216) & 1, l = e / 18432;
                GAIN[e] = (w ? IN(7) : IN(6))[l * D + k] * (1.f + modv(A, F, l, bi, (3 * w + 1) * D + k)); }
        }
    }
    {
        LAS bf16_t* shb = (LAS bf16_t*)F.lds;
        constexpr int SHP = 1024 + 8;
        float* SW = (float*)(F.ws + OFF_SW); const bf16_t* WT = (const bf16_t*)(F.ws + OFF_WT);
        constexpr int U_MLP = DFF / 128, U_QKV = 1536 / 128, U_2K = 2048 / 128, NU = 4 * U_MLP + 2 * U_QKV + 2 * U_2K;
        for (int u = F.bx; u < NU; u += F.G) {
            int r = u, l, w, N, cb; const bf16_t* Wt; const float* bias = nullptr; float* dst;
            if (r < 4 * U_MLP) { l = r / U_MLP; cb = r % U_MLP; w = 1; N = DFF; Wt = WT + WT_W1 + (size_t)l * D * DFF; dst = SW + SW_MLP + l * 9 * DFF; }
            else { r -= 4 * U_MLP;
                if (r < 2 * U_QKV) { const int j = r / U_QKV; l = 3 * j; cb = r % U_QKV; w = 0; N = 1536; Wt = WT + WT_QKV + (size_t)j * D * 1536; dst = SW + SW_QKV + j * 9 * 1536; }
                else { r -= 2 * U_QKV;
                    if (r < U_2K) { l = 1; cb = r; w = 0; N = 2048; Wt = WT + WT_CIN; bias = IN(15); dst = SW + SW_CIN; }
                    else { r -= U_2K; l = 2; cb = r; w = 0; N = 2048; Wt = WT + WT_LIN; dst = SW + SW_LIN; } } }
            __syncthreads();
            for (int i = F.tid; i < 16 * 1024; i += NTHR) { const int bi = i >> 10, k = i & 1023; shb[bi * SHP + k] = bi < 9 ? f2bf(modv(A, F, l, bi, (3 * w) * D + k)) : (bf16_t)0; }
            __syncthreads();
            const int n0 = cb * 128 + F.wave * 16, fr = F.lane & 15, fq = F.lane >> 4;
            const bf16_t* bp = Wt + (size_t)(n0 + fr) * D + 8 * fq;
            const LAS bf16_t* ap = shb + fr * SHP + 8 * fq;
            f32x4 acc = {0.f, 0.f, 0.f, 0.f};
            bf16x8 bfr[32];
#pragma unroll
            for (int ks = 0; ks < 32; ++ks) bfr[ks] = *(const bf16x8*)(bp + 32 * ks);
#pragma unroll
            for (int ks = 0; ks < 32; ++ks) acc = __builtin_amdgcn_mfma_f32_16x16x32_bf16(*(const LAS bf16x8*)(ap + 32 * ks), bfr[ks], acc, 0, 0, 0);
            const float bv = bias ? bias[n0 + fr] : 0.f;
#pragma unroll
            for (int rg = 0; rg < 4; ++rg) { const int bi = 4 * fq + rg; if (bi < 9) dst[bi * N + n0 + fr] = acc[rg] + bv; }
        }
        __syncthreads();
    }
    {
        LAS float* g0 = (LAS float*)F.lds;
        for (int i = F.tid; i < 9 * 1024; i += NTHR) g0[i] = IN(6)[i & 1023] * (1.f + modv(A, F, 0, i >> 10, D + (i & 1023)));
        __syncthreads();
        bf16_t* XG = (bf16_t*)(F.ws + OFF_XG); float* SSQ = (float*)(F.ws + OFF_SSQ);
        const int gw = F.vcu * NWAVES + F.wave, NGW = F.G * NWAVES;
        f32x4 nv[4];
#define XG0_LOAD(row_) do { const float* src_ = (row_) < ML ? IN(0) + (size_t)(row_) * D : IN(2) + (size_t)((row_) - ML) * D; \
            _Pragma("unroll") for (int j = 0; j < 4; ++j) nv[j] = ((const f32x4*)src_)[64 * j + F.lane]; } while (0)
        if (gw < M) XG0_LOAD(gw);
        for (int row = gw; row < M; row += NGW) {
            f32x4 v4[4];
#pragma unroll
            for (int j = 0; j < 4; ++j) v4[j] = nv[j];
            if (row + NGW < M) XG0_LOAD(row + NGW);
            const int bi = row < ML ? (row >> 11) : 8;
            float ss = 0.f;
#pragma unroll
            for (int j = 0; j < 4; ++j) { const f32x4 v = v4[j];
                ss += (v[0] * v[0] + v[1] * v[1]) + (v[2] * v[2] + v[3] * v[3]);
                const f32x4 gv = *(const LAS f32x4*)(g0 + bi * 1024 + 256 * j + 4 * F.lane);
                u32x2 w; w.x = cvt_pk_bf16(v[0] * gv[0], v[1] * gv[1]); w.y = cvt_pk_bf16(v[2] * gv[2], v[3] * gv[3]);
                *(u32x2*)(XG + (size_t)row * D + 256 * j + 4 * F.lane) = w; }
            ss = wave_sum(ss, F.lane);
            if (F.lane < 16) SSQ[(size_t)row * 16 + F.lane] = F.lane == 0 ? ss : 0.f;
        }
#undef XG0_LOAD
        __syncthreads();
    }
}

__device__ __forceinline__ void attn_phase(const Frame& F, char* lds_gen, bool lat_only) {
    bool nomax;
    { const int j = lat_only ? 1 : 0; float gq = fabsf(IN(11)[j * 64 + F.lane]), gk = fabsf(IN(12)[j * 64 + F.lane]);
#pragma unroll
      for (int m = 1; m < 64; m <<= 1) { gq = fmaxf(gq, shx(gq, m, F.lane)); gk = fmaxf(gk, shx(gk, m, F.lane)); }
      const float bound = 8.f * 1.4426950408889634f * 1.02f * gq * gk;
      nomax = __builtin_amdgcn_readfirstlane((int)(bound <= 64.f)) != 0; }
    const bf16_t* Q = (const bf16_t*)(F.ws + OFF_R1); bf16_t* O = (bf16_t*)(F.ws + OFF_R2);
    const bf16_t* Kb = (const bf16_t*)(F.ws + OFF_KV); const bf16_t* Vb = Kb + (size_t)BATCH * TKV * 256;
    const int total = lat_only ? 1024 : 1152, x = F.vcu >> 5, i = F.vcu & 31;
    for (int k = 0;; ++k) {
        int L;
        if (F.aff) { const int idx = k * F.xn + F.xr; L = idx < 128 ? F.xx * 128 + idx : (!lat_only && idx < 144) ? 1024 + F.xx * 16 + (idx - 128) : -1; }
        else if (F.G == 256) L = k < 4 ? x * 128 + k * 32 + i : (k == 4 && i < 16 && !lat_only) ? 1024 + x * 16 + i : -1;
        else { L = F.vcu + k * F.G; if (L >= total) L = -1; }
        if (L < 0) break;
        long qrow0, kvrow0; int h, NT;
        if (L < 1024) { const int b = L >> 7, kvh = (L >> 5) & 3, g = (L >> 3) & 3, qb = L & 7; h = kvh * 4 + g; qrow0 = (long)b * SEQ + qb * 256; kvrow0 = (long)b * TKV; NT = TKV / 64; }
        else { const int uc = L - 1024, b = uc >> 4; h = uc & 15; qrow0 = (long)ML + b * CTXL; kvrow0 = (long)b * TKV; NT = CTXL / 64; }
        if (nomax) attn_body::attn_unit<8, true>(F.tid, qrow0, h, kvrow0, NT, Q, Kb, Vb, O, lds_gen);
        else attn_body::attn_unit<8, false>(F.tid, qrow0, h, kvrow0, NT, Q, Kb, Vb, O, lds_gen);
    }
}
__device__ __forceinline__ void conv31_phase(const Args& A, const Frame& F) {
    const bf16_t* U = (const bf16_t*)(F.ws + OFF_R1); bf16_t* Y = (bf16_t*)(F.ws + OFF_R2);
    const int c0 = 2 * F.tid;
    f32x2 w[31];
#pragma unroll
    for (int k = 0; k < 31; ++k) w[k] = *(const f32x2*)(IN(16) + k * D + c0);
    const f32x2 bdw = *(const f32x2*)(IN(17) + c0), ng = *(const f32x2*)(IN(18) + c0), nb = *(const f32x2*)(IN(19) + c0);
    LAS float* red = (LAS float*)F.lds;
    LAS float* tot = (LAS float*)(F.lds + 1024);
    unsigned pks[46];
#define C31_LOAD(unit_) do { const int row0_ = (unit_) * 16; const int base_ = row0_ < ML ? (row0_ & ~(SEQ - 1)) : ML + ((row0_ - ML) & ~(CTXL - 1)), L_ = row0_ < ML ? SEQ : CTXL, t0_ = row0_ - base_; \
        _Pragma("unroll") for (int ir = 0; ir < 46; ++ir) { const int tt = t0_ + ir - 15, tc = tt < 0 ? 0 : (tt >= L_ ? L_ - 1 : tt); pks[ir] = *(const unsigned*)(U + (size_t)(base_ + tc) * D + c0); } } while (0)
    const int k0 = F.aff ? F.xr : F.bx, kstep = F.aff ? F.xn : F.G, kend = F.aff ? 144 : M / 16;
#define C31_UNIT(k_) (F.aff ? ((k_) < 128 ? F.xx * 128 + (k_) : 1024 + F.xx * 16 + ((k_) - 128)) : (k_))
    if (k0 < kend) C31_LOAD(C31_UNIT(k0));
    for (int kk = k0; kk < kend; kk += kstep) { const int unit = C31_UNIT(kk);
        const int row0 = unit * 16;
        const int base = row0 < ML ? (row0 & ~(SEQ - 1)) : ML + ((row0 - ML) & ~(CTXL - 1)), L = row0 < ML ? SEQ : CTXL, t0 = row0 - base;
        f32x2 acc[16];
#pragma unroll
        for (int tr = 0; tr < 16; ++tr) acc[tr] = bdw;
#pragma unroll
        for (int ir = 0; ir < 46; ++ir) {
            const int tt = t0 + ir - 15;
            const unsigned pk = (tt >= 0 && tt < L) ? pks[ir] : 0u;
            const f32x2 xv = {__uint_as_float(pk << 16), __uint_as_float(pk & 0xffff0000u)};
#pragma unroll
            for (int tr = 0; tr < 16; ++tr) { const int k = ir - tr; if (k >= 0 && k <= 30) acc[tr] += w[k] * xv; }
        }
        asm volatile("" ::: "memory");
        if (kk + kstep < kend) C31_LOAD(C31_UNIT(kk + kstep));
#pragma unroll
        for (int tr = 0; tr < 16; ++tr) {
            const float sv = wave_sum(acc[tr].x + acc[tr].y, F.lane), qv = wave_sum(acc[tr].x * acc[tr].x + acc[tr].y * acc[tr].y, F.lane);
            if (F.lane == 0) { red[F.wave * 32 + tr] = sv; red[F.wave * 32 + 16 + tr] = qv; }
        }
        asm volatile("s_waitcnt lgkmcnt(0)" ::: "memory"); __builtin_amdgcn_s_barrier(); asm volatile("" ::: "memory");
        if (F.tid < 32) { float v = 0.f;
#pragma unroll
            for (int ww = 0; ww < 8; ++ww) v += red[ww * 32 + F.tid];
            tot[F.tid] = v; }
        asm volatile("s_waitcnt lgkmcnt(0)" ::: "memory"); __builtin_amdgcn_s_barrier(); asm volatile("" ::: "memory");
#pragma unroll
        for (int tr = 0; tr < 16; ++tr) {
            const float mean = tot[tr] * (1.f / D), var = tot[16 + tr] * (1.f / D) - mean * mean, rstd = rsqrtf(var + EPS);
            const float y0 = (acc[tr].x - mean) * rstd * ng.x + nb.x, y1 = (acc[tr].y - mean) * rstd * ng.y + nb.y;
            *(unsigned*)(Y + (size_t)(row0 + tr) * D + c0) = cvt_pk_bf16(y0 * fast_sigmoid(y0), y1 * fast_sigmoid(y1));
        }
    }
#undef C31_LOAD
#undef C31_UNIT
    __syncthreads();
}
__device__ __forceinline__ void conv4_phase(const Args& A, const Frame& F) {
    const bf16_t* XB = (const bf16_t*)(F.ws + OFF_R2);
    bf16_t* UF = (bf16_t*)(F.ws + OFF_BIG + 72 * MiB); bf16_t* UB = (bf16_t*)(F.ws + OFF_BIG + 108 * MiB);
    const int gthreads = (F.aff ? F.xn : F.G) * NTHR, gid = (F.aff ? F.xr : F.bx) * NTHR + F.tid;
    const int iend = F.aff ? 288 * 128 : (M / 8) * 128;
    const int cg = gid & 127, c0 = 8 * cg;
    f32x4 wf[4][2], wb[4][2], bf_[2], bb_[2];
#pragma unroll
    for (int k = 0; k < 4; ++k)
#pragma unroll
        for (int hh = 0; hh < 2; ++hh) { wf[k][hh] = *(const f32x4*)(IN(23) + (0 * 4 + k) * D + c0 + 4 * hh); wb[k][hh] = *(const f32x4*)(IN(23) + (1 * 4 + k) * D + c0 + 4 * hh); }
#pragma unroll
    for (int hh = 0; hh < 2; ++hh) { bf_[hh] = *(const f32x4*)(IN(24) + c0 + 4 * hh); bb_[hh] = *(const f32x4*)(IN(24) + D + c0 + 4 * hh); }
    for (int idx = gid; idx < iend; idx += gthreads) {
        const int blk_ = idx >> 7, r0 = (F.aff ? (blk_ < 256 ? F.xx * 256 + blk_ : 2048 + F.xx * 32 + (blk_ - 256)) : blk_) * 8;
        u32x4 p[14];
#pragma unroll
        for (int i = 0; i < 14; ++i) { int rr = r0 - 3 + i; rr = rr < 0 ? 0 : (rr > M - 1 ? M - 1 : rr); p[i] = *(const u32x4*)(XB + (size_t)rr * D + c0); }
#pragma unroll
        for (int o = 0; o < 8; ++o) {
            const int row = r0 + o;
            const int t = row < ML ? (row & (SEQ - 1)) : ((row - ML) & (CTXL - 1)), L = row < ML ? SEQ : CTXL;
            f32x4 vf[2] = {bf_[0], bf_[1]}, vb[2] = {bb_[0], bb_[1]};
#pragma unroll
            for (int dt = 0; dt < 7; ++dt) { const int tt = t + dt - 3;
                if (tt >= 0 && tt < L) { const u32x4 q = p[o + dt];
                    const f32x4 x0 = {__uint_as_float(q.x << 16), __uint_as_float(q.x & 0xffff0000u), __uint_as_float(q.y << 16), __uint_as_float(q.y & 0xffff0000u)};
                    const f32x4 x1 = {__uint_as_float(q.z << 16), __uint_as_float(q.z & 0xffff0000u), __uint_as_float(q.w << 16), __uint_as_float(q.w & 0xffff0000u)};
                    if (dt <= 3) { vf[0] += wf[dt][0] * x0; vf[1] += wf[dt][1] * x1; }
                    if (dt >= 3) { vb[0] += wb[6 - dt][0] * x0; vb[1] += wb[6 - dt][1] * x1; } } }
            u32x4 of, ob;
            of.x = cvt_pk_bf16(vf[0][0], vf[0][1]); of.y = cvt_pk_bf16(vf[0][2], vf[0][3]); of.z = cvt_pk_bf16(vf[1][0], vf[1][1]); of.w = cvt_pk_bf16(vf[1][2], vf[1][3]);
            ob.x = cvt_pk_bf16(vb[0][0], vb[0][1]); ob.y = cvt_pk_bf16(vb[0][2], vb[0][3]); ob.z = cvt_pk_bf16(vb[1][0], vb[1][1]); ob.w = cvt_pk_bf16(vb[1][2], vb[1][3]);
            *(u32x4*)(UF + (size_t)row * D + c0) = of; *(u32x4*)(UB + (size_t)row * D + c0) = ob;
        }
    }
}
typedef float f32x16 __attribute__((ext_vector_type(16)));
template <int DIR>
__device__ __forceinline__ void lru_dir(const Frame& F, int b, int n, int sl) {
    const int lane = F.lane, w = F.wave, col = lane & 31, hi = lane >> 5;
    const int ch = 256 * n + 32 * sl + col;
    const bf16_t* U = (const bf16_t*)(F.ws + OFF_BIG + (DIR ? 108 : 72) * MiB);
    float* HF = (float*)(F.ws + OFF_BIG); const bf16_t* Gb = (const bf16_t*)(F.ws + OFF_R1); bf16_t* Y = (bf16_t*)(F.ws + OFF_R2);
    LAS unsigned char* WL = F.lds;
    LAS f32x2* CAR = (LAS f32x2*)(F.lds + 34816);
    __syncthreads();
    { const float* gw = IN(25);
#pragma unroll 1
      for (int e0 = 0; e0 < 32; e0 += 16) { float wv[16];
#pragma unroll
        for (int e = 0; e < 16; ++e) { const int idx = F.tid + NTHR * (e0 + e), g = idx >> 13, k = (idx >> 5) & 255, c = idx & 31;
            wv[e] = gw[((size_t)((DIR * 2 + g) * 4 + n) * 256 + k) * 256 + 32 * sl + c]; }
#pragma unroll
        for (int e = 0; e < 16; ++e) { const int idx = F.tid + NTHR * (e0 + e), g = idx >> 13, k = (idx >> 5) & 255, c = idx & 31;
            *(LAS bf16_t*)(WL + (g * 32 + c) * 528 + k * 2) = f2bf(wv[e]); } } }
    __syncthreads();
    const float br = IN(26)[(DIR * 2 + 0) * D + ch], bi = IN(26)[(DIR * 2 + 1) * D + ch];
    const float spv = ((const float*)(F.ws + OFF_SP))[DIR * D + ch] * (-8.f * 1.4426950408889634f);
    const unsigned vo_p = (unsigned)((lane >> 4) * D + 8 * (lane & 15)) * 2u;
    LAS unsigned char* AS = F.lds + 40960 + w * 8704;
    const unsigned vo_e = (unsigned)(4 * hi * D + col);
    float Hrun = 0.f;
    u32x4 pf[2][8];
#define LRU_ROW0(step_) ((step_) == 0 ? ML + b * CTXL : b * SEQ + 256 * (DIR ? 8 - (step_) : (step_) - 1))
#define LRU_UOFF(row0_, r_) ((size_t)((row0_) + 32 * w + ((r_) & 3) + 8 * ((r_) >> 2)) * D + 256 * n + 32 * sl)
#define LRU_PREFETCH(step_, hf_) do { const int row0_ = LRU_ROW0(step_); \
        const bf16_t* ua_ = U + (size_t)(row0_ + 32 * w) * D + 256 * n; \
        _Pragma("unroll") for (int j = 0; j < 8; ++j) pf[hf_][j] = ldu<u32x4>(ua_ + (size_t)(4 * j) * D + 128 * (hf_), vo_p); } while (0)
    LRU_PREFETCH(0, 0); LRU_PREFETCH(0, 1);
    for (int step = 0; step < 9; ++step) {
        const int row0 = LRU_ROW0(step);
        float hfv[16]; bf16_t gv[16];
        if (DIR == 1) {
#pragma unroll
            for (int r = 0; r < 16; ++r) { hfv[r] = ldu<float>(HF + LRU_UOFF(row0, r), vo_e * 4u); gv[r] = ldu<bf16_t>(Gb + LRU_UOFF(row0, r), vo_e * 2u); }
        }
        f32x16 ar, ai;
#pragma unroll
        for (int r = 0; r < 16; ++r) { ar[r] = 0.f; ai[r] = 0.f; }
        const LAS unsigned char* wp = WL + col * 528 + 16 * hi;
        bf16_t uc[16];
#pragma unroll
        for (int hf = 0; hf < 2; ++hf) {
#pragma unroll
            for (int j = 0; j < 8; ++j) *(LAS u32x4*)(AS + (4 * j + (lane >> 4)) * 272 + (lane & 15) * 16) = pf[hf][j];
            asm volatile("" ::: "memory");
            if (step + 1 < 9) LRU_PREFETCH(step + 1, hf);
#pragma unroll
            for (int k8 = 0; k8 < 8; ++k8) { const int ks = 8 * hf + k8;
                const bf16x8 af = *(const LAS bf16x8*)(AS + col * 272 + 32 * k8 + 16 * hi);
                const bf16x8 wr = *(const LAS bf16x8*)(wp + 32 * ks), wi = *(const LAS bf16x8*)(wp + 32 * 528 + 32 * ks);
                ar = __builtin_amdgcn_mfma_f32_32x32x16_bf16(af, wr, ar, 0, 0, 0); ai = __builtin_amdgcn_mfma_f32_32x32x16_bf16(af, wi, ai, 0, 0, 0); }
            if (hf == (sl >> 2)) {
#pragma unroll
                for (int r = 0; r < 16; ++r) uc[r] = *(const LAS bf16_t*)(AS + ((r & 3) + 8 * (r >> 2) + 4 * hi) * 272 + ((32 * sl + col) & 127) * 2);
            }
        }
        float a[16], hb[16];
#pragma unroll
        for (int r = 0; r < 16; ++r) {
            const int tk = 32 * w + (r & 3) + 8 * (r >> 2) + 4 * hi;
            const float rr = fast_sigmoid(ar[r] + br), ii = fast_sigmoid(ai[r] + bi);
            const float av = __builtin_amdgcn_exp2f(spv * rr);
            float mult = __builtin_amdgcn_sqrtf(fmaxf(1.f - av * av, 0.f));
            if (step == 0 && tk == (DIR ? 255 : 0)) mult = 1.f;
            a[r] = av; hb[r] = mult * ii * bf2f(uc[r]);
        }
        float Aq[4], Bq[4], pA[4], pB[4];
#pragma unroll
        for (int q = 0; q < 4; ++q) { float H = 0.f, Ac = 1.f;
#pragma unroll
            for (int ee = 0; ee < 4; ++ee) { const int r = 4 * q + (DIR ? 3 - ee : ee); H = a[r] * H + hb[r]; Ac *= a[r]; hb[r] = H; a[r] = Ac; }
            Aq[q] = Ac; Bq[q] = H; pA[q] = shx(Ac, 32, lane); pB[q] = shx(H, 32, lane); }
        float Ac = 1.f, Hc = 0.f, Ain[4], Hin[4];
        const bool mine_first = DIR ? (hi == 1) : (hi == 0);
#pragma unroll
        for (int qq = 0; qq < 4; ++qq) { const int q = DIR ? 3 - qq : qq;
            const float A0 = mine_first ? Aq[q] : pA[q], B0 = mine_first ? Bq[q] : pB[q], A1 = mine_first ? pA[q] : Aq[q], B1 = mine_first ? pB[q] : Bq[q];
            const float i0A = Ac, i0H = Hc; Hc = A0 * Hc + B0; Ac *= A0;
            const float i1A = Ac, i1H = Hc; Hc = A1 * Hc + B1; Ac *= A1;
            Ain[q] = mine_first ? i0A : i1A; Hin[q] = mine_first ? i0H : i1H; }
#pragma unroll
        for (int r = 0; r < 16; ++r) { hb[r] += a[r] * Hin[r >> 2]; a[r] *= Ain[r >> 2]; }
        const int buf = step & 1;
        if (hi == 0) CAR[(buf * 8 + w) * 32 + col] = (f32x2){Ac, Hc};
        asm volatile("s_waitcnt lgkmcnt(0)" ::: "memory"); __builtin_amdgcn_s_barrier(); asm volatile("" ::: "memory");
        float S = Hrun, HinG = 0.f;
#pragma unroll
        for (int jj = 0; jj < 8; ++jj) { const int j = DIR ? 7 - jj : jj; const f32x2 c = CAR[(buf * 8 + j) * 32 + col]; if (j == w) HinG = S; S = c.x * S + c.y; }
        Hrun = S;
#pragma unroll
        for (int r = 0; r < 16; ++r) {
            const float h = hb[r] + a[r] * HinG;
            if (DIR == 0) stu<float>(HF + LRU_UOFF(row0, r), vo_e * 4u, h); else stu<bf16_t>(Y + LRU_UOFF(row0, r), vo_e * 2u, f2bf((hfv[r] + h) * bf2f(gv[r])));
        }
    }
}
__device__ __forceinline__ void lru_phase(const Frame& F) {
    if (F.aff) { for (int k = F.xr; k < 32; k += F.xn) { const int b = F.xx, n = (k >> 3) & 3, sl = k & 7; lru_dir<0>(F, b, n, sl); lru_dir<1>(F, b, n, sl); } }
    else for (int u = F.vcu; u < BATCH * 4 * 8; u += F.G) { const int b = u >> 5, n = (u >> 3) & 3, sl = u & 7; lru_dir<0>(F, b, n, sl); lru_dir<1>(F, b, n, sl); }
#undef LRU_PREFETCH
#undef LRU_ROW0
#undef LRU_UOFF
    __syncthreads();
}
enum { PH_PRO0 = 0, PH_PRO1 = 1, PH_L0 = 2 };
constexpr int N_PHASES = 23;
enum { ST_QKV = 0, ST_ATT, ST_OUT, ST_UP, ST_DOWN, ST_CIN, ST_CONV, ST_LIN, ST_CONV4, ST_SCAN };
__device__ __forceinline__ int stage_of(int l, int s) {
    if (l == 1) return s == 0 ? ST_CIN : s == 1 ? ST_CONV : s == 2 ? ST_OUT : s == 3 ? ST_UP : ST_DOWN;
    if (l == 2) return s == 0 ? ST_LIN : s == 1 ? ST_CONV4 : s == 2 ? ST_SCAN : s == 3 ? ST_OUT : s == 4 ? ST_UP : ST_DOWN;
    return s == 0 ? ST_QKV : s == 1 ? ST_ATT : s == 2 ? ST_OUT : s == 3 ? ST_UP : ST_DOWN;
}
__device__ __forceinline__ int gemm_descs(const Args& A, const Frame& F, int l, int st, pg8::Gemm& g, pg8::Sched& S, pg8::Epi& E) {
    bf16_t* WT = (bf16_t*)(F.ws + OFF_WT); bf16_t* XG = (bf16_t*)(F.ws + OFF_XG); bf16_t* Hb = (bf16_t*)(F.ws + OFF_BIG);
    bf16_t* R1 = (bf16_t*)(F.ws + OFF_R1); bf16_t* R2 = (bf16_t*)(F.ws + OFF_R2);
    bf16_t* Kb = (bf16_t*)(F.ws + OFF_KV); bf16_t* Vb = Kb + (size_t)BATCH * TKV * 256;
    float* SSQ = (float*)(F.ws + OFF_SSQ); const float* MODF = (const float*)(F.ws + OFF_MODF); const float* GAIN = (const float*)(F.ws + OFF_GAIN); const float* SW = (const float*)(F.ws + OFF_SW);
    const bool lat_only = l == 3; const int j = l / 3;
    const bool up = st == ST_UP, down = st == ST_DOWN, outp = st == ST_OUT, qkv = st == ST_QKV, cin = st == ST_CIN, lin = st == ST_LIN;
    const int ek = up ? pg8::EK_MLP1 : (down || outp) ? pg8::EK_RES : qkv ? pg8::EK_QKV : cin ? pg8::EK_GLU : lin ? pg8::EK_LRUIN : 0;
    const size_t wt_off = up ? WT_W1 + (size_t)l * D * DFF : down ? WT_W2 + (size_t)l * D * DFF : outp ? (l == 1 ? WT_COUT : l == 2 ? WT_LOUT : WT_WO + (size_t)j * D * D)
                        : qkv ? WT_QKV + (size_t)j * D * 1536 : cin ? WT_CIN : WT_LIN;
    g.A = down ? Hb : outp ? R2 : XG; g.Bt = WT + wt_off; g.K = down ? DFF : D;
    g.tstepB = (cin ? 128L : 256L) * g.K * 2; g.hstepB = (cin ? 1024L : qkv ? 16L : 128L) * g.K * 2; g.bmap = qkv ? 1 : 0;
    S.nM0 = lat_only ? 64 : 72; S.nN0 = up ? 16 : (down || outp) ? 4 : qkv ? 6 : 8; S.pm00 = 0; S.pn00 = 0;
    const bool two = qkv && lat_only; S.nM1 = two ? 8 : 0; S.nN1 = two ? 2 : 0; S.pm01 = 64; S.pn01 = 4; S.G = F.G; S.c = F.bx;
    S.aff = F.aff; S.xx = F.xx; S.xr = F.xr; S.xn = F.xn; S.nctx = lat_only ? (qkv ? 2 : 0) : S.nN0;
    E.kind = ek; E.ssq = SSQ; E.N = up ? DFF : qkv ? 1536 : 2048;
    E.sw = SW + (up ? SW_MLP + l * 9 * DFF : qkv ? SW_QKV + j * 9 * 1536 : cin ? SW_CIN : SW_LIN);
    E.o0 = up ? Hb : R1; E.o1 = qkv ? Kb : R2; E.o2 = Vb;
    E.xl = F.out; E.xc = (float*)(F.ws + OFF_XC); E.xg = XG; E.ssq_out = SSQ;
    const bool first_res = outp && l == 0;
    E.xrl = first_res ? IN(0) : (const float*)F.out; E.xrc = first_res ? IN(2) : (const float*)(F.ws + OFF_XC);
    E.gate = MODF + (size_t)l * 9 * 6144 + (down ? 5 * D : 2 * D);
    E.bias = (outp && l == 1) ? IN(21) : nullptr;
    E.gain = down ? (l < 3 ? GAIN + (size_t)((l + 1) * 2 + 0) * 9 * D : nullptr) : GAIN + (size_t)(l * 2 + 1) * 9 * D;
    E.qg = IN(11) + j * 64; E.kg = IN(12) + j * 64; E.rope = (const float*)(F.ws + OFF_ROPE);
    return ek;
}

namespace chain {
using namespace pg8;
enum { T_OUT = 0, T_UP = 1, T_DOWN = 2, T_IN = 3 };
constexpr int Q_OFF_WORDS = 16384, C_OFF_WORDS = 32768, MB_POS = 16, MB_RDY = 17, MB_NEXT = 18, END = 1 << 20;
struct Ctx { int l, P, nin, qkv3, x, nlist, pos0, nodeps; unsigned* head; unsigned* cnt; };
__device__ __forceinline__ void decode(const Ctx& c0, int pos, int& type, int& pm, int& pn) {
    int l_ = c0.l; asm volatile("" : "+s"(l_));
    struct { int P, nin, qkv3, x; } c; c.P = l_ == 3 ? 8 : 9; c.qkv3 = l_ == 2; c.nin = l_ == 3 ? 0 : (l_ == 2 ? 6 : 8); c.x = c0.x;
    int j;
    if (c.P == 9) {
        if (pos < 4) { type = T_OUT; j = 8; pn = pos; }
        else if (pos < 36) { type = T_OUT; j = (pos - 4) >> 2; pn = (pos - 4) & 3; }
        else if (pos < 52) { type = T_UP; j = 8; pn = pos - 36; }
        else if (pos < 184) { const int q = pos - 52;
            if (q < 32) { type = T_UP; j = q >> 2; pn = q & 3; }
            else if (q < 36) { type = T_DOWN; j = 8; pn = q - 32; }
            else { const int q2 = q - 36, cg = 1 + (q2 >> 5), r = q2 & 31; type = T_UP; j = r >> 2; pn = 4 * cg + (r & 3); } }
        else if (pos < 216) { type = T_DOWN; j = (pos - 184) >> 2; pn = (pos - 184) & 3; }
        else { int q = pos - 216; const int nin8 = c.qkv3 ? 2 : c.nin; type = T_IN;
            if (q < nin8) { j = 8; pn = c.qkv3 ? 4 + q : q; } else { q -= nin8; j = q / c.nin; pn = q % c.nin; } }
    } else {
        const int nO = 4 * c.P, nU = 16 * c.P, nD = 4 * c.P;
        if (pos < nO) { type = T_OUT; j = pos >> 2; pn = pos & 3; }
        else if (pos < nO + nU) { const int q = pos - nO, cg = q / nO, r = q % nO; type = T_UP; j = r >> 2; pn = 4 * cg + (r & 3); }
        else if (pos < nO + nU + nD) { const int q = pos - nO - nU; type = T_DOWN; j = q >> 2; pn = q & 3; }
        else { const int q = pos - nO - nU - nD; type = T_IN; j = q / c.nin; pn = q % c.nin; }
    }
    pm = j < 8 ? 8 * c.x + j : 64 + c.x;
}
__device__ __forceinline__ unsigned* dep_word(const Ctx& c, int type, int pm, unsigned& need) {
    need = type == T_UP ? 32u : type == T_DOWN ? 128u : type == T_IN ? 32u : 0u;
    if (c.nodeps) need = 0u;
    return c.cnt + ((c.l * 3 + (type > 0 ? type - 1 : 0)) * 72 + pm) * 16;
}
__device__ __forceinline__ int unit_descs(const Args& A, const Frame& F, int l, int type, Gemm& g, Epi& E) {
    Sched S;
    const int le = type == T_IN ? l + 1 : l;
    const int st = type == T_OUT ? ST_OUT : type == T_UP ? ST_UP : type == T_DOWN ? ST_DOWN : (l == 0 ? ST_CIN : l == 1 ? ST_LIN : ST_QKV);
    return gemm_descs(A, F, le, st, g, S, E);
}
struct Stg { const char* A; const char* B; int K; long hB, tB; int bmap; };
__device__ __forceinline__ Stg unit_stage(const Args& A, const Frame& F, int l, int type) {
    Gemm g; Epi E; (void)unit_descs(A, F, l, type, g, E);
    Stg s; s.A = (const char*)g.A; s.B = (const char*)g.Bt; s.K = g.K; s.hB = g.hstepB; s.tB = g.tstepB; s.bmap = g.bmap; return s;
}
__device__ __forceinline__ int stream(const Args& A, const Frame& F, const Ctx& c, LAS unsigned char* lds, volatile LAS unsigned* MISC, const int pos0) {
    const int wid = F.wave, wr = wid >> 2, wc = wid & 3;
    int tid = tid_now(F.wave);
    int lane = tid & 63, fr = lane & 15, fq = lane >> 4;
#define CH_VOFF(vA_, vB_, K_, bm_) do { _Pragma("unroll") for (int _i = 0; _i < 2; ++_i) { int R_, C_; stage_rc(tid * 16 + _i * 8192, R_, C_); \
        const int Rb_ = (bm_) ? qkvmap(R_) : ((R_ & ~31) + perm32(R_ & 31)); vA_[_i] = (unsigned)(R_ * (K_) + C_) * 2u; vB_[_i] = (unsigned)(Rb_ * (K_) + C_) * 2u; } } while (0)
    const unsigned ldsw = (unsigned)wid * 1024u;
    int aoff = lds_byte(wr * 64 + fr, fq * 8), boff = lds_byte(wc * 32 + fr, fq * 8);
    const size_t kstep = (size_t)(BK * 2);
#define PG8_SA(b, h) (((b) * 2 + (h)) * HTB)
#define PG8_SB(b, h) ((4 + (b) * 2 + (h)) * HTB)
#define CH_STAGE_A(bufoff, gbase) do { _Pragma("unroll") for (int _i = 0; _i < 2; ++_i) \
        __builtin_amdgcn_global_load_lds((const unsigned*)((const char*)(gbase) + vA[_i]), (LAS unsigned*)(lds + (bufoff) + ldsw + _i * 8192), 16, 0, 0); } while (0)
#define CH_STAGE_B(bufoff, gbase) do { _Pragma("unroll") for (int _i = 0; _i < 2; ++_i) \
        __builtin_amdgcn_global_load_lds((const unsigned*)((const char*)(gbase) + vB[_i]), (LAS unsigned*)(lds + (bufoff) + ldsw + _i * 8192), 16, 0, 0); } while (0)
#define PG8_LDA(dst, b, h) do { _Pragma("unroll") for (int m = 0; m < 4; ++m) _Pragma("unroll") for (int k = 0; k < 2; ++k) dst[m][k] = *(const LAS bf16x8*)(lds + PG8_SA(b, h) + aoff + m * 2048 + k * 1024); } while (0)
#define PG8_LDB(dst, b, h) do { _Pragma("unroll") for (int n = 0; n < 2; ++n) _Pragma("unroll") for (int k = 0; k < 2; ++k) dst[n][k] = *(const LAS bf16x8*)(lds + PG8_SB(b, h) + boff + n * 2048 + k * 1024); } while (0)
#define PG8_MMA(ai, bj, At, Bt) do { __builtin_amdgcn_s_setprio(1); _Pragma("unroll") for (int m = 0; m < 4; ++m) _Pragma("unroll") for (int n = 0; n < 2; ++n) _Pragma("unroll") for (int k = 0; k < 2; ++k) \
        acc[ai][bj][m][n] = __builtin_amdgcn_mfma_f32_16x16x32_bf16(Bt[n][k], At[m][k], acc[ai][bj][m][n], 0, 0, 0); __builtin_amdgcn_s_setprio(0); } while (0)
#define PG8_WAIT_V(n) asm volatile("s_waitcnt vmcnt(" #n ")" ::: "memory")
#define PG8_WAIT_L(n) asm volatile("s_waitcnt lgkmcnt(" #n ")" ::: "memory")
#define PG8_BAR __builtin_amdgcn_s_barrier()
#define PG8_SCHED __builtin_amdgcn_sched_barrier(0)
    int type, pm, pn; decode(c, pos0, type, pm, pn);
    int Kc; unsigned vA[2], vB[2]; size_t hA, hB; const char* cA; const char* cB;
    { const Stg s0 = unit_stage(A, F, c.l, type); Kc = s0.K; CH_VOFF(vA, vB, Kc, s0.bmap); hA = (size_t)HALF * Kc * 2; hB = (size_t)s0.hB;
      cA = s0.A + (size_t)pm * 2 * hA; cB = s0.B + (size_t)pn * (size_t)s0.tB; }
    f32x4 acc[2][2][4][2];
#pragma unroll
    for (int a = 0; a < 2; ++a)
#pragma unroll
        for (int b = 0; b < 2; ++b)
#pragma unroll
            for (int m = 0; m < 4; ++m)
#pragma unroll
                for (int n = 0; n < 2; ++n) acc[a][b][m][n] = (f32x4){0.f, 0.f, 0.f, 0.f};
    bf16x8 At[4][2], B0[2][2], B1[2][2];
    CH_STAGE_B(PG8_SB(0, 0), cB); CH_STAGE_B(PG8_SB(0, 1), cB + hB); CH_STAGE_A(PG8_SA(0, 0), cA); CH_STAGE_A(PG8_SA(0, 1), cA + hA);
    if (wr == 1) PG8_BAR;
    PG8_WAIT_V(2); PG8_BAR;
    CH_STAGE_B(PG8_SB(1, 0), cB + kstep); CH_STAGE_A(PG8_SA(1, 0), cA + kstep); CH_STAGE_B(PG8_SB(1, 1), cB + hB + kstep);
    PG8_WAIT_V(6); PG8_BAR;
    int ret = END;
    for (;;) {
        const int nt = Kc / BK;
        { asm volatile("" : "+v"(vA[0]), "+v"(vA[1]), "+v"(vB[0]), "+v"(vB[1])); tid = tid_now(F.wave); lane = tid & 63; fr = lane & 15; fq = lane >> 4;
          aoff = lds_byte(wr * 64 + fr, fq * 8); boff = lds_byte(wc * 32 + fr, fq * 8); }
        bool stream_on = false; int npos = END;
        const char* nA = cA; const char* nB = cB; int Kn = Kc; size_t hAn = hA, hBn = hB;
        int ntype = 0, npm = 0, npn = 0;
        unsigned depv = 0u;
        for (int t = 0; t < nt; t += 2) {
            const bool last = (t == nt - 2);
            const char* a1 = cA + (size_t)(t + 1) * kstep;
            const char* a2 = cA + (size_t)(t + 2) * kstep; const char* b2 = cB + (size_t)(t + 2) * kstep;
            if (wid == 0 && (t == nt - 4 || last)) {
                const int np = __builtin_amdgcn_readfirstlane((int)MISC[MB_NEXT]);
                unsigned need = 0u; unsigned* dw = c.cnt;
                if (np < c.nlist) { int ty, p_, q_; decode(c, np, ty, p_, q_); dw = dep_word(c, ty, p_, need); }
                if (!last) { if (need) depv = __hip_atomic_load(dw, __ATOMIC_RELAXED, __HIP_MEMORY_SCOPE_AGENT); }
                else { const unsigned dv = (unsigned)__builtin_amdgcn_readfirstlane((int)depv);
                    if (lane == 0) MISC[MB_RDY] = (dv >= need) ? 1u : 0u;
                    asm volatile("s_waitcnt lgkmcnt(0)" ::: "memory"); }
            }
            if (last) {
                asm volatile("" ::: "memory"); PG8_BAR; asm volatile("" ::: "memory");
                npos = __builtin_amdgcn_readfirstlane((int)MISC[MB_NEXT]); const int rdy = __builtin_amdgcn_readfirstlane((int)MISC[MB_RDY]);
                stream_on = (npos < c.nlist) && rdy != 0;
                if (stream_on && type != T_IN && npos >= 24 * c.P) stream_on = false;
                a2 = cA; b2 = cB;
            }
            PG8_LDB(B0, 0, 0); PG8_LDB(B1, 0, 1); PG8_SCHED; PG8_LDA(At, 0, 0); CH_STAGE_A(PG8_SA(1, 1), a1 + hA);
            if (last && stream_on) {
                decode(c, npos, ntype, npm, npn); const Stg sn = unit_stage(A, F, c.l, ntype);
                Kn = sn.K; CH_VOFF(vA, vB, Kn, sn.bmap); hAn = (size_t)HALF * Kn * 2; hBn = (size_t)sn.hB;
                nA = sn.A + (size_t)npm * 2 * hAn; nB = sn.B + (size_t)npn * (size_t)sn.tB;
                hA = hAn; hB = hBn; a2 = nA; b2 = nB;
            }
            const char* a3 = a2 + kstep; const char* b3 = b2 + kstep;
            PG8_WAIT_V(8); PG8_WAIT_L(0); PG8_BAR; PG8_MMA(0, 0, At, B0); PG8_MMA(0, 1, At, B1); PG8_BAR; PG8_SCHED;
            PG8_LDA(At, 0, 1); CH_STAGE_B(PG8_SB(0, 0), b2); CH_STAGE_B(PG8_SB(0, 1), b2 + hB); CH_STAGE_A(PG8_SA(0, 0), a2);
            PG8_WAIT_V(8); PG8_WAIT_L(0); PG8_BAR; PG8_MMA(1, 0, At, B0); PG8_MMA(1, 1, At, B1); PG8_BAR; PG8_SCHED;
            PG8_LDB(B0, 1, 0); PG8_LDB(B1, 1, 1); PG8_SCHED; PG8_LDA(At, 1, 0); CH_STAGE_A(PG8_SA(0, 1), a2 + hA);
            PG8_WAIT_V(8); PG8_WAIT_L(0); PG8_BAR; PG8_MMA(0, 0, At, B0); PG8_MMA(0, 1, At, B1); PG8_BAR; PG8_SCHED;
            PG8_LDA(At, 1, 1); CH_STAGE_B(PG8_SB(1, 0), b3); CH_STAGE_B(PG8_SB(1, 1), b3 + hB); CH_STAGE_A(PG8_SA(1, 0), a3);
            PG8_WAIT_V(8); PG8_WAIT_L(0); PG8_BAR; PG8_MMA(1, 0, At, B0); PG8_MMA(1, 1, At, B1); PG8_BAR; PG8_SCHED;
        }
        if (wr == 0) PG8_BAR;
        unsigned nposv = 0u;
        if (stream_on && tid_now(F.wave) == 0) nposv = c.pos0 + __hip_atomic_fetch_add(c.head, 1u, __ATOMIC_RELAXED, __HIP_MEMORY_SCOPE_AGENT);
        { const Unit cur{pm, pn}; Gemm g; Epi E; const int ek = unit_descs(A, F, c.l, type, g, E);
          const int ln = tid_now(F.wave) & 63;
          const int fr_ = ln & 15, fq_ = ln >> 4;
          switch (ek) {
          case EK_MLP1: epilogue<EK_MLP1>(lds, E, acc, cur, wr, wc, fr_, fq_); break;
          case EK_RES: epilogue<EK_RES>(lds, E, acc, cur, wr, wc, fr_, fq_); break;
          case EK_GLU: epilogue<EK_GLU>(lds, E, acc, cur, wr, wc, fr_, fq_); break;
          case EK_LRUIN: epilogue<EK_LRUIN>(lds, E, acc, cur, wr, wc, fr_, fq_); break;
          default: epilogue<EK_QKV>(lds, E, acc, cur, wr, wc, fr_, fq_); break;
          } }
        asm volatile("s_waitcnt vmcnt(0)" ::: "memory");
        if (type != T_IN && (tid_now(F.wave) & 63) == 0) (void)__hip_atomic_fetch_add(c.cnt + ((c.l * 3 + type) * 72 + pm) * 16, 1u, __ATOMIC_RELAXED, __HIP_MEMORY_SCOPE_AGENT);
        if (!stream_on) { ret = npos < c.nlist ? npos : END; break; }
        if (tid_now(F.wave) == 0) MISC[MB_NEXT] = nposv;
#pragma unroll
        for (int a = 0; a < 2; ++a)
#pragma unroll
            for (int b = 0; b < 2; ++b)
#pragma unroll
                for (int m = 0; m < 4; ++m)
#pragma unroll
                    for (int n = 0; n < 2; ++n) acc[a][b][m][n] = (f32x4){0.f, 0.f, 0.f, 0.f};
        pm = npm; pn = npn; type = ntype; cA = nA; cB = nB; Kc = Kn;
        if (wr == 1) PG8_BAR;
    }
    PG8_WAIT_V(0);
    PG8_BAR;
#undef PG8_SA
#undef PG8_SB
#undef CH_STAGE_A
#undef CH_STAGE_B
#undef CH_VOFF
#undef PG8_LDA
#undef PG8_LDB
#undef PG8_MMA
#undef PG8_WAIT_V
#undef PG8_WAIT_L
#undef PG8_BAR
#undef PG8_SCHED
    return ret;
}
__device__ __forceinline__ void chain_phase(const Args& A, const Frame& F, int l, volatile LAS unsigned* MISC, int seg = -1) {
    Ctx c; c.l = l; c.P = l == 3 ? 8 : 9; c.nin = l == 3 ? 0 : 8; c.qkv3 = l == 2; c.x = (int)(xb_xcc_id() & 7u);
    if (c.qkv3) c.nin = 6;
    c.nlist = 24 * c.P + (l == 3 ? 0 : c.qkv3 ? 50 : 8 * c.P);
    c.pos0 = 0; c.nodeps = 0;
    if (seg == 1) { c.pos0 = 4 * c.P; c.nlist = 20 * c.P; c.nodeps = 1; }
    unsigned* ctl = (unsigned*)(F.ws + OFF_CTL);
    c.head = ctl + Q_OFF_WORDS + (l * 8 + c.x) * 64; c.cnt = ctl + C_OFF_WORDS;
    int pend = -1; bool in_seen = false;
    for (;;) {
        int pos = pend;
        if (pos < 0) {
            if (tid_now(F.wave) == 0) MISC[MB_POS] = c.pos0 + __hip_atomic_fetch_add(c.head, 1u, __ATOMIC_RELAXED, __HIP_MEMORY_SCOPE_AGENT);
            __syncthreads(); pos = __builtin_amdgcn_readfirstlane((int)MISC[MB_POS]); __syncthreads();
        }
        if (pos >= c.nlist) break;
        { int ty, p_, q_; decode(c, pos, ty, p_, q_); unsigned need; unsigned* dw = dep_word(c, ty, p_, need);
          if (F.wave == 0 && need) { unsigned sp = 0;
              while ((unsigned)__builtin_amdgcn_readfirstlane((int)__hip_atomic_load(dw, __ATOMIC_RELAXED, __HIP_MEMORY_SCOPE_AGENT)) < need) { __builtin_amdgcn_s_sleep(4); if (++sp > (1u << 22)) break; } }
          __syncthreads(); }
        if (pos >= 24 * c.P && !in_seen) { in_seen = true; asm volatile("s_waitcnt vmcnt(0)\n\tbuffer_inv sc0\n\ts_waitcnt vmcnt(0)" ::: "memory"); __syncthreads(); }
        if (tid_now(F.wave) == 0) MISC[MB_NEXT] = c.pos0 + __hip_atomic_fetch_add(c.head, 1u, __ATOMIC_RELAXED, __HIP_MEMORY_SCOPE_AGENT);
        __syncthreads();
        pend = stream(A, F, c, F.lds, MISC, pos);
        if (pend == END) break;
    }
    __syncthreads();
}
}
__global__ void __launch_bounds__(NTHR, 2) mk_fwd(Args A) {
    extern __shared__ __attribute__((aligned(16))) unsigned char lds_raw[];
    Frame F;
    F.lds = (LAS unsigned char*)lds_raw; F.out = A.out; F.ws = A.ws;
    F.tid = threadIdx.x; F.lane = F.tid & 63; F.wave = __builtin_amdgcn_readfirstlane(F.tid >> 6);
    F.G = gridDim.x; { const int bx = blockIdx.x; F.vcu = (F.G % 8 == 0) ? (bx % 8) * (F.G / 8) + bx / 8 : bx; }
    F.aff = 0; F.xx = 0; F.xr = 0; F.xn = 1;
    volatile LAS unsigned* MISC = (volatile LAS unsigned*)(F.lds + LDSCTL_OFF);
    if (threadIdx.x < 16) MISC[threadIdx.x] = 0u;
    __syncthreads();
    XcdBarrier bar = xcd_barrier_post((unsigned*)(GAS unsigned*)(A.ws + OFF_CTL + 16384), MISC + 8);
    const bool chain_req = MK_CHAIN && A.ph_lo == 0 && A.ph_hi == N_PHASES;
    int wv0 = __builtin_amdgcn_readfirstlane((int)threadIdx.x >> 6);
#define FTID() do { const int t_ = tid_now(F.wave); F.tid = t_; F.lane = t_ & 63; } while (0)
#define FRESH() do { int wv_ = wv0; asm volatile("" : "+s"(wv_)); F.wave = wv_; F.tid = 0; F.lane = 0; \
          KArgs ka = (KArgs)__builtin_amdgcn_kernarg_segment_ptr(); asm volatile("" : "+s"(ka)); F.ka = ka; \
          unsigned long long w = (unsigned long long)ka->ws, o = (unsigned long long)ka->out; \
          F.ws = (unsigned char*)(GAS unsigned char*)w; F.out = (float*)(GAS float*)o; \
          int gg = gridDim.x, bx = blockIdx.x; asm volatile("" : "+s"(gg), "+s"(bx)); F.G = gg; F.vcu = (gg % 8 == 0) ? (bx % 8) * (gg / 8) + bx / 8 : bx; F.bx = bx; \
          int af_ = aff_all; asm volatile("" : "+s"(af_)); F.aff = af_; F.xx = (int)(xb_xcc_id() & 7u); int xr_ = xr_all, xn_ = xn_all; asm volatile("" : "+s"(xr_), "+s"(xn_)); F.xr = xr_; F.xn = xn_; } while (0)
    int aff_all = 0, xr_all = 0, xn_all = 1;
    if (A.ph_lo <= PH_PRO0 && PH_PRO0 < A.ph_hi) { FRESH(); FTID(); phase_pro0(A, F); if (PH_PRO0 + 1 < A.ph_hi) xcd_barrier(bar, tid_now(F.wave)); }
    if (A.ph_lo <= PH_PRO1 && PH_PRO1 < A.ph_hi) { FRESH(); FTID(); phase_pro1(A, F); if (PH_PRO1 + 1 < A.ph_hi) xcd_barrier(bar, tid_now(F.wave)); }
    if (MK_AFFINE && chain_req) {
        bool ok = true;
        { unsigned* bw = (unsigned*)(GAS unsigned*)(A.ws + OFF_CTL + 16384);
#pragma unroll
          for (int j = 0; j < 16; ++j) { const unsigned cn = xb_ld(&bw[XB_XCNT(j)]); ok = ok && ((j < 8) ? (cn > 0u) : (cn == 0u)); } }
        aff_all = __builtin_amdgcn_readfirstlane(ok ? 1 : 0);
        xr_all = __builtin_amdgcn_readfirstlane((int)MISC[12]); xn_all = __builtin_amdgcn_readfirstlane((int)MISC[8]); if (xn_all < 1) xn_all = 1;
    }
#define PH_BARRIER() do { if (F.aff) xcd_local_barrier(bar, tid_now(F.wave)); else xcd_barrier(bar, tid_now(F.wave)); } while (0)
    for (int ph = A.ph_lo < PH_L0 ? PH_L0 : A.ph_lo; ph < A.ph_hi; ++ph) {
        FRESH();
        const int q = ph - PH_L0;
        int l, s;
        if (q < 5) { l = 0; s = q; } else if (q < 10) { l = 1; s = q - 5; } else if (q < 16) { l = 2; s = q - 10; } else { l = 3; s = q - 16; }
        const int st = stage_of(l, s);
#ifdef PROBE_UPCHAIN
        if (st == ST_UP && A.ph_lo == 0 && A.ph_hi == N_PHASES) { chain::chain_phase(A, F, l, MISC, 1); if (ph + 1 < A.ph_hi) PH_BARRIER(); continue; }
#endif
        if (chain_req && st == ST_OUT) {
            bool ok = true;
            { unsigned* bw = (unsigned*)(F.ws + OFF_CTL + 16384);
#pragma unroll
              for (int j = 0; j < 16; ++j) { const unsigned cn = xb_ld(&bw[XB_XCNT(j)]); ok = ok && ((j < 8) ? (cn > 0u) : (cn == 0u)); } }
            if (ok) { chain::chain_phase(A, F, l, MISC); ph += (l < 3 ? 3 : 2); if (ph + 1 < A.ph_hi) PH_BARRIER(); continue; }
        }
        pg8::Gemm g{}; pg8::Sched S{}; pg8::Epi E{};
        const int ek = gemm_descs(A, F, l, st, g, S, E);
        switch (ek) {
        case pg8::EK_MLP1: pg8::gemm_phase<pg8::EK_MLP1>(F.lds, tid_now(F.wave), g, S, E); break;
        case pg8::EK_RES: pg8::gemm_phase<pg8::EK_RES>(F.lds, tid_now(F.wave), g, S, E); break;
        case pg8::EK_GLU: pg8::gemm_phase<pg8::EK_GLU>(F.lds, tid_now(F.wave), g, S, E); break;
        case pg8::EK_LRUIN: pg8::gemm_phase<pg8::EK_LRUIN>(F.lds, tid_now(F.wave), g, S, E); break;
        case pg8::EK_QKV: pg8::gemm_phase<pg8::EK_QKV>(F.lds, tid_now(F.wave), g, S, E); break;
        default: break;
        }
#ifdef PROBE_DUP
        if (st == PROBE_DUP) {
            switch (ek) {
            case pg8::EK_MLP1: pg8::gemm_phase<pg8::EK_MLP1>(F.lds, tid_now(F.wave), g, S, E); break;
            case pg8::EK_GLU: pg8::gemm_phase<pg8::EK_GLU>(F.lds, tid_now(F.wave), g, S, E); break;
            case pg8::EK_LRUIN: pg8::gemm_phase<pg8::EK_LRUIN>(F.lds, tid_now(F.wave), g, S, E); break;
            case pg8::EK_QKV: pg8::gemm_phase<pg8::EK_QKV>(F.lds, tid_now(F.wave), g, S, E); break;
            default: break;
            }
            if (st == ST_ATT) { FTID(); attn_phase(F, (char*)lds_raw, l == 3); }
            else if (st == ST_CONV) { FTID(); conv31_phase(A, F); }
            else if (st == ST_CONV4) { FTID(); conv4_phase(A, F); }
            else if (st == ST_SCAN) { FTID(); lru_phase(F); }
            xcd_barrier(bar, tid_now(F.wave));
        }
#endif
        if (st == ST_ATT) { FTID(); attn_phase(F, (char*)lds_raw, l == 3); }
        else if (st == ST_CONV) { FTID(); conv31_phase(A, F); }
        else if (st == ST_CONV4) { FTID(); conv4_phase(A, F); }
        else if (st == ST_SCAN) { FTID(); lru_phase(F); }
        if (ph + 1 < A.ph_hi) PH_BARRIER();
    }
#undef FRESH
#undef FTID
}
__global__ void k_xg(XPtr X, const float* GAINt  , bf16_t* XG, float* SSQ) {
    __shared__ float red[4];
    const int row = blockIdx.x, tid = threadIdx.x, bi = row_bidx(row);
    const float4 v = ((const float4*)X.row(row))[tid];
    const float ss = block_sum256(v.x * v.x + v.y * v.y + v.z * v.z + v.w * v.w, red);
    const float4 g = ((const float4*)(GAINt + (size_t)bi * D))[tid];
    bf16_t* o = XG + (size_t)row * D + tid * 4;
    o[0] = f2bf(v.x * g.x); o[1] = f2bf(v.y * g.y); o[2] = f2bf(v.z * g.z); o[3] = f2bf(v.w * g.w);
    if (tid < 16) SSQ[(size_t)row * 16 + tid] = tid == 0 ? ss : 0.f;
}

template <typename AT, class EPI>
static void gemm(hipStream_t st, const AT* A, int lda, const float* W, int ldw, int Mr, int N, int K, EPI e) {
    hipLaunchKernelGGL((naive_gemm<AT, EPI>), dim3(N / 64, Mr / 64), dim3(256), 0, st, A, lda, W, ldw, K, e);
}
#ifndef MK_CHAIN
#define MK_CHAIN 1
#endif
#ifndef MK_N_LAUNCHES
#define MK_N_LAUNCHES 1
#endif
static int g_grid = 0;
static void fast(hipStream_t st, void* const* d_in, void* d_out, void* d_ws, int lo, int hi) {
    Args a{}; for (int i = 0; i < 29; ++i) a.in[i] = (const float*)d_in[i];
    a.out = (float*)d_out; a.ws = (unsigned char*)d_ws; a.ph_lo = lo; a.ph_hi = hi;
    hipLaunchKernelGGL(mk_fwd, dim3(g_grid), dim3(NTHR), LDS_BYTES, st, a);
}
extern "C" void kernel_launch(void* const* d_in, const int* in_sizes, int n_in, void* d_out, int out_size, void* d_ws, size_t ws_size, hipStream_t stream) {
    if (n_in != 29 || out_size != ML * D || ws_size < WS_END) { fprintf(stderr, "kernel_launch: unexpected shapes (n_in %d out %d ws %zu)\n", n_in, out_size, ws_size); return; }
    if (g_grid == 0) {
        int dev = 0, cus = 0, per_cu = 0;
        if (hipGetDevice(&dev) != hipSuccess || hipDeviceGetAttribute(&cus, hipDeviceAttributeMultiprocessorCount, dev) != hipSuccess) { fprintf(stderr, "kernel_launch: device query failed\n"); g_grid = -1; return; }
        if (hipFuncSetAttribute((const void*)mk_fwd, hipFuncAttributeMaxDynamicSharedMemorySize, LDS_BYTES) != hipSuccess) { fprintf(stderr, "kernel_launch: hipFuncSetAttribute failed\n"); g_grid = -1; return; }
        if (hipOccupancyMaxActiveBlocksPerMultiprocessor(&per_cu, (const void*)mk_fwd, NTHR, LDS_BYTES) != hipSuccess || per_cu < 1) { fprintf(stderr, "kernel_launch: occupancy query says %d blocks per CU\n", per_cu); (void)hipGetLastError(); }
        g_grid = cus;
    }
    if (g_grid < 0) return;
    (void)in_sizes;
    (void)hipMemsetAsync((unsigned char*)d_ws + OFF_CTL, 0, 1 * MiB, stream);
#ifdef PROBE_K
    fast(stream, d_in, d_out, d_ws, 0, PROBE_K);
    (void)hipMemsetAsync((unsigned char*)d_ws + OFF_CTL, 0, 1 * MiB, stream);
#endif
    if (MK_N_LAUNCHES == 1) fast(stream, d_in, d_out, d_ws, 0, N_PHASES);
    else for (int p = 0; p < N_PHASES; ++p) fast(stream, d_in, d_out, d_ws, p, p + 1);
}
```

Before: 2.290 ms.

## Keep mid-layer residual in bf16, use DPP/permlane reductions, relocate LRU buffers

Mid-block residual updates now read and write bf16 copies of the residual stream instead of fp32, through new epilogue variants (RESO, RESO2, RES2). Only the final layer's down projection writes fp32. Wave and cross-half reductions move from ds_bpermute to DPP and permlane16/32 swaps. Other changes: LRU scratch buffers get per-batch placement, the LRU MFMA loop gets software-pipelined LDS loads, the MLP1 epilogue stores directly instead of going through an LDS transpose, and a new per-XCD dependency counter gates the last layer's up projection. This cuts residual memory traffic and reduction latency, but rounding the residual to bf16 between layers lowers accuracy.

Result: faster. 2.194 ms (-4.2%).

```diff
diff --git a/kernel.hip b/kernel.hip
--- a/kernel.hip
+++ b/kernel.hip
@@ -219,15 +219,33 @@
 static_assert(WT_END * 2 <= 88 * MiB, "weight copies fit their region");
 constexpr int SW_MLP = 0, SW_QKV = SW_MLP + 4 * 9 * DFF, SW_CIN = SW_QKV + 2 * 9 * 1536, SW_LIN = SW_CIN + 9 * 2048, SW_END = SW_LIN + 9 * 2048;
 static_assert(SW_END * 4 <= (int)MiB, "SW fits");
+__device__ __forceinline__ unsigned char* lru_base(unsigned char* ws, int kind  , int b, bool ctx) {
+    const size_t pitch = kind == 0 ? 4096 : 2048;
+    const size_t sub = kind == 0 ? 0 : (kind == 1 ? 2 : 3);
+    if (!ctx) return ws + (OFF_BIG + ((size_t)16 * b) * MiB + sub * 4 * MiB) - (size_t)b * 2048 * pitch;
+    return ws + (OFF_BIG + ((size_t)128 + 2 * b) * MiB + sub * (MiB / 2)) - ((size_t)16384 + 256 * (size_t)b) * pitch;
+}
 constexpr size_t OFF_MODP = OFF_BIG;
 constexpr size_t OFF_ROPE = OFF_TAB, OFF_SP = OFF_TAB + 16384;
 
 __device__ __forceinline__ unsigned cvt_pk_bf16(float lo, float hi) { f32x2 v = {lo, hi}; typedef __bf16 bf16x2_t __attribute__((ext_vector_type(2))); bf16x2_t b = __builtin_convertvector(v, bf16x2_t); return __builtin_bit_cast(unsigned, b); }
 __device__ __forceinline__ float shx(float v, int mask, int lane) { return __builtin_bit_cast(float, __builtin_amdgcn_ds_bpermute((lane ^ mask) << 2, __builtin_bit_cast(int, v))); }
+template <int CTRL> __device__ __forceinline__ float dpp_f(float v) { return __builtin_bit_cast(float, __builtin_amdgcn_update_dpp(0, __builtin_bit_cast(int, v), CTRL, 0xf, 0xf, false)); }
+__device__ __forceinline__ float sum_x16_x32(float v) {
+    { auto rr = __builtin_amdgcn_permlane16_swap(__float_as_uint(v), __float_as_uint(v), false, false); v = __uint_as_float(rr[0]) + __uint_as_float(rr[1]); }
+    { auto rr = __builtin_amdgcn_permlane32_swap(__float_as_uint(v), __float_as_uint(v), false, false); v = __uint_as_float(rr[0]) + __uint_as_float(rr[1]); }
+    return v;
+}
+__device__ __forceinline__ float other_half(float v, int hi) {
+    auto rr = __builtin_amdgcn_permlane32_swap(__float_as_uint(v), __float_as_uint(v), false, false); return __uint_as_float(hi ? rr[0] : rr[1]);
+}
 __device__ __forceinline__ float wave_sum(float v, int lane) {
-#pragma unroll
-    for (int o = 1; o < 64; o <<= 1) v += shx(v, o, lane);
-    return v;
+    (void)lane;
+    v += dpp_f<0xB1>(v);
+    v += dpp_f<0x4E>(v);
+    v += dpp_f<0x141>(v);
+    v += dpp_f<0x140>(v);
+    return sum_x16_x32(v);
 }
 __device__ __forceinline__ float fast_sigmoid(float x) { return __builtin_amdgcn_rcpf(1.f + __builtin_amdgcn_exp2f(-1.4426950408889634f * x)); }
 
@@ -340,7 +358,7 @@
 };
 struct Gemm { const bf16_t* A; const bf16_t* Bt; int K; long tstepB, hstepB; int bmap; };
 
-enum { EK_MLP1 = 1, EK_RES = 2, EK_GLU = 3, EK_LRUIN = 4, EK_QKV = 5 };
+enum { EK_MLP1 = 1, EK_RES = 2, EK_GLU = 3, EK_LRUIN = 4, EK_QKV = 5, EK_RESO = 6, EK_RESO2 = 7, EK_RES2 = 8 };
 struct Epi {
     int kind;
     const float* ssq;
@@ -354,21 +372,15 @@
     const float* gain;
     bf16_t* xg; float* ssq_out;
     const float* qg; const float* kg; const float* rope;
+    bf16_t* xmb; int xmid; bf16_t* xbl; bf16_t* xbc;
 };
 
-__device__ __forceinline__ void st_tile64(LAS unsigned char* sc, int lane, int fr, int fq, const u32x4& w, void* ubase, unsigned pitch) {
-    *(LAS u32x4*)(sc + fr * 64 + ((fq ^ ((fr >> 1) & 3)) * 16)) = w;
-    const u32x4 t = *(const LAS u32x4*)(sc + (lane >> 2) * 64 + (((lane & 3) ^ ((lane >> 3) & 3)) * 16));
-    stu<u32x4>(ubase, (unsigned)(lane >> 2) * pitch + (unsigned)(lane & 3) * 16u, t);
-}
 template <int KIND>
 __device__ __forceinline__ void epilogue(LAS unsigned char* lds, const Epi& E, f32x4 (&acc)[2][2][4][2], const Unit& u, int wr, int wc, int fr, int fq) {
     const int bi = u.pm < 64 ? (u.pm >> 3) : 8;
     const int rbase = u.pm * BM + wr * 64 + fr, lane = (fq << 4) | fr;
-    LAS unsigned char* const scA = lds + 3 * HTB + (wr * 4 + wc) * 1024; LAS unsigned char* const scB = scA + 8192;
-    const int rowu = u.pm * BM + wr * 64;
     float rsall[2][4];
-    if constexpr (KIND != EK_RES) {
+    if constexpr (KIND != EK_RES && KIND != EK_RESO && KIND != EK_RESO2 && KIND != EK_RES2) {
         f32x4 pp[2][4];
 #pragma unroll
         for (int ai = 0; ai < 2; ++ai)
@@ -377,7 +389,7 @@
 #pragma unroll
         for (int ai = 0; ai < 2; ++ai)
 #pragma unroll
-            for (int m = 0; m < 4; ++m) { float sq = (pp[ai][m][0] + pp[ai][m][1]) + (pp[ai][m][2] + pp[ai][m][3]); sq += shx(sq, 16, lane); sq += shx(sq, 32, lane); rsall[ai][m] = rsqrtf(sq * (1.f / D) + EPS); }
+            for (int m = 0; m < 4; ++m) { float sq = (pp[ai][m][0] + pp[ai][m][1]) + (pp[ai][m][2] + pp[ai][m][3]); sq = sum_x16_x32(sq); rsall[ai][m] = rsqrtf(sq * (1.f / D) + EPS); }
     }
     if constexpr (KIND == EK_MLP1) {
         const int c0 = u.pn * BM + wc * 32 + 8 * fq;
@@ -390,14 +402,16 @@
         for (int ai = 0; ai < 2; ++ai)
 #pragma unroll
             for (int m = 0; m < 4; ++m) { const int r = rbase + ai * HALF + m * 16; const float rs = rsall[ai][m];
-                bf16_t* rowu_p = E.o0 + (size_t)(rowu + ai * HALF + m * 16) * DFF + u.pn * BM + wc * 32; (void)r;
+                bf16_t* rowp = E.o0 + (size_t)r * DFF + c0;
 #pragma unroll
                 for (int bj = 0; bj < 2; ++bj) { f32x4 v0 = acc[ai][bj][m][0] * rs + sw[bj][0], v1 = acc[ai][bj][m][1] * rs + sw[bj][1];
 #pragma unroll
                     for (int j = 0; j < 4; ++j) { const float a = fmaxf(v0[j], 0.f), b = fmaxf(v1[j], 0.f); v0[j] = a * a; v1[j] = b * b; }
                     u32x4 w; w.x = cvt_pk_bf16(v0[0], v0[1]); w.y = cvt_pk_bf16(v0[2], v0[3]); w.z = cvt_pk_bf16(v1[0], v1[1]); w.w = cvt_pk_bf16(v1[2], v1[3]);
-                    st_tile64(bj ? scB : scA, lane, fr, fq, w, rowu_p + bj * HALF, DFF * 2u); } }
-    } else if constexpr (KIND == EK_RES) {
+                    *(u32x4*)(rowp + bj * HALF) = w; } }
+    } else if constexpr (KIND == EK_RES || KIND == EK_RESO || KIND == EK_RESO2 || KIND == EK_RES2) {
+        constexpr bool OUTP = KIND == EK_RESO || KIND == EK_RESO2;
+        constexpr bool IN_F32 = KIND == EK_RESO, OUT_F32 = KIND == EK_RES;
         const int trow = u.pm * BM + wr * 64 - (u.pm < 64 ? 0 : ML);
         const int cw = u.pn * BM + wc * 32;
         const float* xr_u = (u.pm < 64 ? E.xrl : E.xrc) + (size_t)trow * D + cw;
@@ -415,35 +429,58 @@
         float qs[8];
 #pragma unroll
         for (int g8 = 0; g8 < 8; ++g8) qs[g8] = 0.f;
+        bf16_t* xm_u = E.xmb + (size_t)(u.pm * BM + wr * 64) * D + cw;
+        bf16_t* xb_u = (u.pm < 64 ? E.xbl + (size_t)(u.pm >> 3) * 4194304 + (size_t)((u.pm & 7) * 256 + wr * 64) * D : E.xbc + (size_t)(u.pm - 64) * 524288 + (size_t)(wr * 64) * D) + cw;
+        const bf16_t* xin_u = OUTP ? xb_u : xm_u; bf16_t* xout_u = OUTP ? xm_u : xb_u;
+        const unsigned vo2 = (unsigned)(fr * D + 8 * fq) * 2u;
+        LAS unsigned char* sm_w = lds + 3 * HTB + wid_ * 1024 + fr * 64 + ((fq ^ ((fr >> 1) & 3)) * 16);
+        const LAS unsigned char* sm_r = lds + 3 * HTB + wid_ * 1024 + (lane >> 2) * 64 + (((lane & 3) ^ ((lane >> 3) & 3)) * 16);
+#define RES_ROW(g8_) (((g8_) >> 2) * HALF + ((g8_) & 3) * 16)
+#define RES_TAIL(g8_) do { \
+                if constexpr (!OUT_F32) { u32x4 wm; wm.x = cvt_pk_bf16(x0[0], x0[1]); wm.y = cvt_pk_bf16(x0[2], x0[3]); wm.z = cvt_pk_bf16(x1[0], x1[1]); wm.w = cvt_pk_bf16(x1[2], x1[3]); \
+                    *(LAS u32x4*)sm_w = wm; { const u32x4 tm = *(const LAS u32x4*)sm_r; stu<u32x4>(xout_u + (size_t)RES_ROW(g8_) * D + bj * HALF, vsg, tm); } } \
+                else { float* w_ = xw_u + (size_t)RES_ROW(g8_) * D + bj * HALF; \
+                    *(LAS f32x4*)(sx_w + pw0) = x0; *(LAS f32x4*)(sx_w + pw1) = x1; \
+                    { const f32x4 t0 = *(const LAS f32x4*)sx_r, t1 = *(const LAS f32x4*)(sx_r + 8192); stu<f32x4>(w_, vsx, t0); stu<f32x4>(w_ + 8 * D, vsx, t1); } } \
+                if (E.gain) { \
+                    qs[g8_] += (x0[0] * x0[0] + x0[1] * x0[1]) + (x0[2] * x0[2] + x0[3] * x0[3]) + (x1[0] * x1[0] + x1[1] * x1[1]) + (x1[2] * x1[2] + x1[3] * x1[3]); \
+                    const f32x4 y0 = x0 * gn0, y1 = x1 * gn1; \
+                    u32x4 w; w.x = cvt_pk_bf16(y0[0], y0[1]); w.y = cvt_pk_bf16(y0[2], y0[3]); w.z = cvt_pk_bf16(y1[0], y1[1]); w.w = cvt_pk_bf16(y1[2], y1[3]); \
+                    *(LAS u32x4*)sg_w = w; \
+                    { const u32x4 tw = *(const LAS u32x4*)sg_r; stu<u32x4>(xg_u + (size_t)RES_ROW(g8_) * D + bj * HALF, vsg, tw); } } } while (0)
 #pragma unroll
         for (int bj = 0; bj < 2; ++bj) {
             const int c = cw + bj * HALF + 8 * fq;
             const f32x4 gt0 = *(const f32x4*)(E.gate + (size_t)bi * 6144 + c), gt1 = *(const f32x4*)(E.gate + (size_t)bi * 6144 + c + 4);
             const f32x4 bs0 = E.bias ? *(const f32x4*)(E.bias + c) : (f32x4){0.f, 0.f, 0.f, 0.f}, bs1 = E.bias ? *(const f32x4*)(E.bias + c + 4) : (f32x4){0.f, 0.f, 0.f, 0.f};
             const f32x4 gn0 = E.gain ? *(const f32x4*)(E.gain + (size_t)bi * D + c) : (f32x4){0.f, 0.f, 0.f, 0.f}, gn1 = E.gain ? *(const f32x4*)(E.gain + (size_t)bi * D + c + 4) : (f32x4){0.f, 0.f, 0.f, 0.f};
-#define RES_ROW(g8_) (((g8_) >> 2) * HALF + ((g8_) & 3) * 16)
-            f32x4 xr[4][2];
-#pragma unroll
-            for (int g8 = 0; g8 < 4; ++g8) { const float* q_ = xr_u + (size_t)RES_ROW(g8) * D + bj * HALF; xr[g8][0] = ldu_nt<f32x4>(q_, vo4); xr[g8][1] = ldu_nt<f32x4>(q_ + 4, vo4); }
-#pragma unroll
-            for (int g8 = 0; g8 < 8; ++g8) { const int ai = g8 >> 2, m = g8 & 3;
-                const f32x4 xc0 = xr[g8 & 3][0], xc1 = xr[g8 & 3][1];
-                if (g8 < 4) { const float* q_ = xr_u + (size_t)RES_ROW(g8 + 4) * D + bj * HALF; xr[g8 & 3][0] = ldu_nt<f32x4>(q_, vo4); xr[g8 & 3][1] = ldu_nt<f32x4>(q_ + 4, vo4); }
-                const f32x4 x0 = xc0 + gt0 * (acc[ai][bj][m][0] + bs0), x1 = xc1 + gt1 * (acc[ai][bj][m][1] + bs1);
-                float* w_ = xw_u + (size_t)RES_ROW(g8) * D + bj * HALF;
-                *(LAS f32x4*)(sx_w + pw0) = x0; *(LAS f32x4*)(sx_w + pw1) = x1;
-                { const f32x4 t0 = *(const LAS f32x4*)sx_r, t1 = *(const LAS f32x4*)(sx_r + 8192); stu<f32x4>(w_, vsx, t0); stu<f32x4>(w_ + 8 * D, vsx, t1); }
-                if (E.gain) {
-                    qs[g8] += (x0[0] * x0[0] + x0[1] * x0[1]) + (x0[2] * x0[2] + x0[3] * x0[3]) + (x1[0] * x1[0] + x1[1] * x1[1]) + (x1[2] * x1[2] + x1[3] * x1[3]);
-                    const f32x4 y0 = x0 * gn0, y1 = x1 * gn1;
-                    u32x4 w; w.x = cvt_pk_bf16(y0[0], y0[1]); w.y = cvt_pk_bf16(y0[2], y0[3]); w.z = cvt_pk_bf16(y1[0], y1[1]); w.w = cvt_pk_bf16(y1[2], y1[3]);
-                    *(LAS u32x4*)sg_w = w;
-                    { const u32x4 tw = *(const LAS u32x4*)sg_r; stu<u32x4>(xg_u + (size_t)RES_ROW(g8) * D + bj * HALF, vsg, tw); } } }
-        }
+            if constexpr (!IN_F32) {
+                u32x4 xm[8];
+#pragma unroll
+                for (int g8 = 0; g8 < 8; ++g8) xm[g8] = ldu_nt<u32x4>(xin_u + (size_t)RES_ROW(g8) * D + bj * HALF, vo2);
+#pragma unroll
+                for (int g8 = 0; g8 < 8; ++g8) { const int ai = g8 >> 2, m = g8 & 3; const u32x4 q = xm[g8];
+                    const f32x4 xc0 = {__uint_as_float(q.x << 16), __uint_as_float(q.x & 0xffff0000u), __uint_as_float(q.y << 16), __uint_as_float(q.y & 0xffff0000u)};
+                    const f32x4 xc1 = {__uint_as_float(q.z << 16), __uint_as_float(q.z & 0xffff0000u), __uint_as_float(q.w << 16), __uint_as_float(q.w & 0xffff0000u)};
+                    const f32x4 x0 = xc0 + gt0 * (acc[ai][bj][m][0] + bs0), x1 = xc1 + gt1 * (acc[ai][bj][m][1] + bs1);
+                    RES_TAIL(g8); }
+            } else {
+                f32x4 xr[4][2];
+#pragma unroll
+                for (int g8 = 0; g8 < 4; ++g8) { const float* q_ = xr_u + (size_t)RES_ROW(g8) * D + bj * HALF; xr[g8][0] = ldu_nt<f32x4>(q_, vo4); xr[g8][1] = ldu_nt<f32x4>(q_ + 4, vo4); }
+#pragma unroll
+                for (int g8 = 0; g8 < 8; ++g8) { const int ai = g8 >> 2, m = g8 & 3;
+                    const f32x4 xc0 = xr[g8 & 3][0], xc1 = xr[g8 & 3][1];
+                    if (g8 < 4) { const float* q_ = xr_u + (size_t)RES_ROW(g8 + 4) * D + bj * HALF; xr[g8 & 3][0] = ldu_nt<f32x4>(q_, vo4); xr[g8 & 3][1] = ldu_nt<f32x4>(q_ + 4, vo4); }
+                    const f32x4 x0 = xc0 + gt0 * (acc[ai][bj][m][0] + bs0), x1 = xc1 + gt1 * (acc[ai][bj][m][1] + bs1);
+                    RES_TAIL(g8); }
+            }
+        }
+#undef RES_TAIL
         if (E.gain) {
             float* sq_u = E.ssq_out + (size_t)(u.pm * BM + wr * 64) * 16 + 4 * u.pn + wc;
 #pragma unroll
-            for (int g8 = 0; g8 < 8; ++g8) { float q = qs[g8]; q += shx(q, 16, lane); q += shx(q, 32, lane);
+            for (int g8 = 0; g8 < 8; ++g8) { float q = sum_x16_x32(qs[g8]);
                 if (fq == 0) stu<float>(sq_u + (size_t)RES_ROW(g8) * 16, (unsigned)fr * 64u, q); }
         }
 #undef RES_ROW
@@ -508,7 +545,7 @@
                     for (int n = 0; n < 2; ++n)
 #pragma unroll
                         for (int j = 0; j < 4; ++j) q += x1[n][j] * x1[n][j] + x2[n][j] * x2[n][j];
-                    q += shx(q, 16, lane); q += shx(q, 32, lane);
+                    q = sum_x16_x32(q);
                     const float hr = rsqrtf(q * (1.f / 64.f) + EPS) * osc;
 #pragma unroll
                     for (int n = 0; n < 2; ++n) { x1[n] = x1[n] * gg[0][n] * hr; x2[n] = x2[n] * gg[1][n] * hr; }
@@ -1056,7 +1093,6 @@
 }
 __device__ __forceinline__ void conv4_phase(const Args& A, const Frame& F) {
     const bf16_t* XB = (const bf16_t*)(F.ws + OFF_R2);
-    bf16_t* UF = (bf16_t*)(F.ws + OFF_BIG + 72 * MiB); bf16_t* UB = (bf16_t*)(F.ws + OFF_BIG + 108 * MiB);
     const int gthreads = (F.aff ? F.xn : F.G) * NTHR, gid = (F.aff ? F.xr : F.bx) * NTHR + F.tid;
     const int iend = F.aff ? 288 * 128 : (M / 8) * 128;
     const int cg = gid & 127, c0 = 8 * cg;
@@ -1069,6 +1105,8 @@
     for (int hh = 0; hh < 2; ++hh) { bf_[hh] = *(const f32x4*)(IN(24) + c0 + 4 * hh); bb_[hh] = *(const f32x4*)(IN(24) + D + c0 + 4 * hh); }
     for (int idx = gid; idx < iend; idx += gthreads) {
         const int blk_ = idx >> 7, r0 = (F.aff ? (blk_ < 256 ? F.xx * 256 + blk_ : 2048 + F.xx * 32 + (blk_ - 256)) : blk_) * 8;
+        const bool cx_ = r0 >= ML; const int bb4 = cx_ ? (r0 - ML) >> 8 : r0 >> 11;
+        bf16_t* UF = (bf16_t*)lru_base(F.ws, 1, bb4, cx_); bf16_t* UB = (bf16_t*)lru_base(F.ws, 2, bb4, cx_);
         u32x4 p[14];
 #pragma unroll
         for (int i = 0; i < 14; ++i) { int rr = r0 - 3 + i; rr = rr < 0 ? 0 : (rr > M - 1 ? M - 1 : rr); p[i] = *(const u32x4*)(XB + (size_t)rr * D + c0); }
@@ -1096,8 +1134,8 @@
 __device__ __forceinline__ void lru_dir(const Frame& F, int b, int n, int sl) {
     const int lane = F.lane, w = F.wave, col = lane & 31, hi = lane >> 5;
     const int ch = 256 * n + 32 * sl + col;
-    const bf16_t* U = (const bf16_t*)(F.ws + OFF_BIG + (DIR ? 108 : 72) * MiB);
-    float* HF = (float*)(F.ws + OFF_BIG); const bf16_t* Gb = (const bf16_t*)(F.ws + OFF_R1); bf16_t* Y = (bf16_t*)(F.ws + OFF_R2);
+    const bf16_t* Ul = (const bf16_t*)lru_base(F.ws, DIR ? 2 : 1, b, false); const bf16_t* Uc = (const bf16_t*)lru_base(F.ws, DIR ? 2 : 1, b, true);
+    float* HFl = (float*)lru_base(F.ws, 0, b, false); float* HFc = (float*)lru_base(F.ws, 0, b, true); const bf16_t* Gb = (const bf16_t*)(F.ws + OFF_R1); bf16_t* Y = (bf16_t*)(F.ws + OFF_R2);
     LAS unsigned char* WL = F.lds;
     LAS f32x2* CAR = (LAS f32x2*)(F.lds + 34816);
     __syncthreads();
@@ -1121,7 +1159,7 @@
 #define LRU_ROW0(step_) ((step_) == 0 ? ML + b * CTXL : b * SEQ + 256 * (DIR ? 8 - (step_) : (step_) - 1))
 #define LRU_UOFF(row0_, r_) ((size_t)((row0_) + 32 * w + ((r_) & 3) + 8 * ((r_) >> 2)) * D + 256 * n + 32 * sl)
 #define LRU_PREFETCH(step_, hf_) do { const int row0_ = LRU_ROW0(step_); \
-        const bf16_t* ua_ = U + (size_t)(row0_ + 32 * w) * D + 256 * n; \
+        const bf16_t* ua_ = ((step_) == 0 ? Uc : Ul) + (size_t)(row0_ + 32 * w) * D + 256 * n; \
         _Pragma("unroll") for (int j = 0; j < 8; ++j) pf[hf_][j] = ldu<u32x4>(ua_ + (size_t)(4 * j) * D + 128 * (hf_), vo_p); } while (0)
     LRU_PREFETCH(0, 0); LRU_PREFETCH(0, 1);
     for (int step = 0; step < 9; ++step) {
@@ -1129,7 +1167,7 @@
         float hfv[16]; bf16_t gv[16];
         if (DIR == 1) {
 #pragma unroll
-            for (int r = 0; r < 16; ++r) { hfv[r] = ldu<float>(HF + LRU_UOFF(row0, r), vo_e * 4u); gv[r] = ldu<bf16_t>(Gb + LRU_UOFF(row0, r), vo_e * 2u); }
+            for (int r = 0; r < 16; ++r) { hfv[r] = ldu<float>((step == 0 ? HFc : HFl) + LRU_UOFF(row0, r), vo_e * 4u); gv[r] = ldu<bf16_t>(Gb + LRU_UOFF(row0, r), vo_e * 2u); }
         }
         f32x16 ar, ai;
 #pragma unroll
@@ -1142,11 +1180,13 @@
             for (int j = 0; j < 8; ++j) *(LAS u32x4*)(AS + (4 * j + (lane >> 4)) * 272 + (lane & 15) * 16) = pf[hf][j];
             asm volatile("" ::: "memory");
             if (step + 1 < 9) LRU_PREFETCH(step + 1, hf);
-#pragma unroll
-            for (int k8 = 0; k8 < 8; ++k8) { const int ks = 8 * hf + k8;
-                const bf16x8 af = *(const LAS bf16x8*)(AS + col * 272 + 32 * k8 + 16 * hi);
-                const bf16x8 wr = *(const LAS bf16x8*)(wp + 32 * ks), wi = *(const LAS bf16x8*)(wp + 32 * 528 + 32 * ks);
-                ar = __builtin_amdgcn_mfma_f32_32x32x16_bf16(af, wr, ar, 0, 0, 0); ai = __builtin_amdgcn_mfma_f32_32x32x16_bf16(af, wi, ai, 0, 0, 0); }
+            bf16x8 af_c = *(const LAS bf16x8*)(AS + col * 272 + 16 * hi), wr_c = *(const LAS bf16x8*)(wp + 32 * (8 * hf)), wi_c = *(const LAS bf16x8*)(wp + 32 * 528 + 32 * (8 * hf));
+#pragma unroll
+            for (int k8 = 0; k8 < 8; ++k8) { const int ks = 8 * hf + k8 + 1;
+                bf16x8 af_n = af_c, wr_n = wr_c, wi_n = wi_c;
+                if (k8 < 7) { af_n = *(const LAS bf16x8*)(AS + col * 272 + 32 * (k8 + 1) + 16 * hi); wr_n = *(const LAS bf16x8*)(wp + 32 * ks); wi_n = *(const LAS bf16x8*)(wp + 32 * 528 + 32 * ks); }
+                ar = __builtin_amdgcn_mfma_f32_32x32x16_bf16(af_c, wr_c, ar, 0, 0, 0); ai = __builtin_amdgcn_mfma_f32_32x32x16_bf16(af_c, wi_c, ai, 0, 0, 0);
+                af_c = af_n; wr_c = wr_n; wi_c = wi_n; }
             if (hf == (sl >> 2)) {
 #pragma unroll
                 for (int r = 0; r < 16; ++r) uc[r] = *(const LAS bf16_t*)(AS + ((r & 3) + 8 * (r >> 2) + 4 * hi) * 272 + ((32 * sl + col) & 127) * 2);
@@ -1167,7 +1207,7 @@
         for (int q = 0; q < 4; ++q) { float H = 0.f, Ac = 1.f;
 #pragma unroll
             for (int ee = 0; ee < 4; ++ee) { const int r = 4 * q + (DIR ? 3 - ee : ee); H = a[r] * H + hb[r]; Ac *= a[r]; hb[r] = H; a[r] = Ac; }
-            Aq[q] = Ac; Bq[q] = H; pA[q] = shx(Ac, 32, lane); pB[q] = shx(H, 32, lane); }
+            Aq[q] = Ac; Bq[q] = H; pA[q] = other_half(Ac, hi); pB[q] = other_half(H, hi); }
         float Ac = 1.f, Hc = 0.f, Ain[4], Hin[4];
         const bool mine_first = DIR ? (hi == 1) : (hi == 0);
 #pragma unroll
@@ -1188,7 +1228,7 @@
 #pragma unroll
         for (int r = 0; r < 16; ++r) {
             const float h = hb[r] + a[r] * HinG;
-            if (DIR == 0) stu<float>(HF + LRU_UOFF(row0, r), vo_e * 4u, h); else stu<bf16_t>(Y + LRU_UOFF(row0, r), vo_e * 2u, f2bf((hfv[r] + h) * bf2f(gv[r])));
+            if (DIR == 0) stu<float>((step == 0 ? HFc : HFl) + LRU_UOFF(row0, r), vo_e * 4u, h); else stu<bf16_t>(Y + LRU_UOFF(row0, r), vo_e * 2u, f2bf((hfv[r] + h) * bf2f(gv[r])));
         }
     }
 }
@@ -1215,7 +1255,7 @@
     float* SSQ = (float*)(F.ws + OFF_SSQ); const float* MODF = (const float*)(F.ws + OFF_MODF); const float* GAIN = (const float*)(F.ws + OFF_GAIN); const float* SW = (const float*)(F.ws + OFF_SW);
     const bool lat_only = l == 3; const int j = l / 3;
     const bool up = st == ST_UP, down = st == ST_DOWN, outp = st == ST_OUT, qkv = st == ST_QKV, cin = st == ST_CIN, lin = st == ST_LIN;
-    const int ek = up ? pg8::EK_MLP1 : (down || outp) ? pg8::EK_RES : qkv ? pg8::EK_QKV : cin ? pg8::EK_GLU : lin ? pg8::EK_LRUIN : 0;
+    const int ek = up ? pg8::EK_MLP1 : down ? (l == 3 ? pg8::EK_RES : pg8::EK_RES2) : outp ? (l == 0 ? pg8::EK_RESO : pg8::EK_RESO2) : qkv ? pg8::EK_QKV : cin ? pg8::EK_GLU : lin ? pg8::EK_LRUIN : 0;
     const size_t wt_off = up ? WT_W1 + (size_t)l * D * DFF : down ? WT_W2 + (size_t)l * D * DFF : outp ? (l == 1 ? WT_COUT : l == 2 ? WT_LOUT : WT_WO + (size_t)j * D * D)
                         : qkv ? WT_QKV + (size_t)j * D * 1536 : cin ? WT_CIN : WT_LIN;
     g.A = down ? Hb : outp ? R2 : XG; g.Bt = WT + wt_off; g.K = down ? DFF : D;
@@ -1229,6 +1269,7 @@
     E.xl = F.out; E.xc = (float*)(F.ws + OFF_XC); E.xg = XG; E.ssq_out = SSQ;
     const bool first_res = outp && l == 0;
     E.xrl = first_res ? IN(0) : (const float*)F.out; E.xrc = first_res ? IN(2) : (const float*)(F.ws + OFF_XC);
+    E.xmb = R1; E.xmid = outp ? 1 : down ? 2 : 0; E.xbl = (bf16_t*)F.out; E.xbc = (bf16_t*)(F.ws + OFF_XC);
     E.gate = MODF + (size_t)l * 9 * 6144 + (down ? 5 * D : 2 * D);
     E.bias = (outp && l == 1) ? IN(21) : nullptr;
     E.gain = down ? (l < 3 ? GAIN + (size_t)((l + 1) * 2 + 0) * 9 * D : nullptr) : GAIN + (size_t)(l * 2 + 1) * 9 * D;
@@ -1268,6 +1309,7 @@
 __device__ __forceinline__ unsigned* dep_word(const Ctx& c, int type, int pm, unsigned& need) {
     need = type == T_UP ? 32u : type == T_DOWN ? 128u : type == T_IN ? 32u : 0u;
     if (c.nodeps) need = 0u;
+    if (c.l == 3 && type == T_UP && !c.nodeps) { need = 256u; return c.cnt + (14 * 72 + c.x) * 16; }
     return c.cnt + ((c.l * 3 + (type > 0 ? type - 1 : 0)) * 72 + pm) * 16;
 }
 __device__ __forceinline__ int unit_descs(const Args& A, const Frame& F, int l, int type, Gemm& g, Epi& E) {
@@ -1377,12 +1419,16 @@
           switch (ek) {
           case EK_MLP1: epilogue<EK_MLP1>(lds, E, acc, cur, wr, wc, fr_, fq_); break;
           case EK_RES: epilogue<EK_RES>(lds, E, acc, cur, wr, wc, fr_, fq_); break;
+          case EK_RESO: epilogue<EK_RESO>(lds, E, acc, cur, wr, wc, fr_, fq_); break;
+          case EK_RESO2: epilogue<EK_RESO2>(lds, E, acc, cur, wr, wc, fr_, fq_); break;
+          case EK_RES2: epilogue<EK_RES2>(lds, E, acc, cur, wr, wc, fr_, fq_); break;
           case EK_GLU: epilogue<EK_GLU>(lds, E, acc, cur, wr, wc, fr_, fq_); break;
           case EK_LRUIN: epilogue<EK_LRUIN>(lds, E, acc, cur, wr, wc, fr_, fq_); break;
           default: epilogue<EK_QKV>(lds, E, acc, cur, wr, wc, fr_, fq_); break;
           } }
         asm volatile("s_waitcnt vmcnt(0)" ::: "memory");
         if (type != T_IN && (tid_now(F.wave) & 63) == 0) (void)__hip_atomic_fetch_add(c.cnt + ((c.l * 3 + type) * 72 + pm) * 16, 1u, __ATOMIC_RELAXED, __HIP_MEMORY_SCOPE_AGENT);
+        if (c.l == 3 && type == T_OUT && (tid_now(F.wave) & 63) == 0) (void)__hip_atomic_fetch_add(c.cnt + (14 * 72 + c.x) * 16, 1u, __ATOMIC_RELAXED, __HIP_MEMORY_SCOPE_AGENT);
         if (!stream_on) { ret = npos < c.nlist ? npos : END; break; }
         if (tid_now(F.wave) == 0) MISC[MB_NEXT] = nposv;
 #pragma unroll
@@ -1494,6 +1540,9 @@
         switch (ek) {
         case pg8::EK_MLP1: pg8::gemm_phase<pg8::EK_MLP1>(F.lds, tid_now(F.wave), g, S, E); break;
         case pg8::EK_RES: pg8::gemm_phase<pg8::EK_RES>(F.lds, tid_now(F.wave), g, S, E); break;
+        case pg8::EK_RESO: pg8::gemm_phase<pg8::EK_RESO>(F.lds, tid_now(F.wave), g, S, E); break;
+        case pg8::EK_RESO2: pg8::gemm_phase<pg8::EK_RESO2>(F.lds, tid_now(F.wave), g, S, E); break;
+        case pg8::EK_RES2: pg8::gemm_phase<pg8::EK_RES2>(F.lds, tid_now(F.wave), g, S, E); break;
         case pg8::EK_GLU: pg8::gemm_phase<pg8::EK_GLU>(F.lds, tid_now(F.wave), g, S, E); break;
         case pg8::EK_LRUIN: pg8::gemm_phase<pg8::EK_LRUIN>(F.lds, tid_now(F.wave), g, S, E); break;
         case pg8::EK_QKV: pg8::gemm_phase<pg8::EK_QKV>(F.lds, tid_now(F.wave), g, S, E); break;
```
